# Kernel tuning notes

Measured on AMD Instinct MI355X. Metric: run time of the kernel, lower is better.

Reference implementation:

```python
"""Hybrid decoder trunk: DEPTH post-norm (DeepNorm) layers of a parallel-branch gated mixer.

Each layer:
  1. one combined input projection of the residual stream x (B,S,D) gives q/k/v columns for
     three causal token mixers plus three per-channel gate vectors:
       A differential attention (4 heads, two softmax maps per head, learned lambda,
         per-head RMSNorm, T5 relative bias),
       B stick-breaking attention (8 heads, sigmoid breaks in log space, strictly causal,
         no positional encoding),
       C dilated sliding-window attention (3 head groups x 4 heads, (window, dilation) =
         (128,1),(512,4),(2048,16), keys gathered by stride, group outputs of the same head slot
         combined by their softmax denominators, T5 relative bias);
     each branch is projected to D_MODEL, merged as sum_i sigmoid(gate_i) * branch_i, then one
     output projection; x <- LayerNorm(alpha * x + mixer(x)).
  2. squared-ReLU MLP plus gated per-layer input embedding:
     x <- LayerNorm(alpha * x + MLP(x) + sigmoid(x W_g) * (p[i] W_p)).
Inputs: x (BATCH, SEQ, D_MODEL), p (DEPTH, BATCH, SEQ, 256), stacked per-layer weights, one
relative-bias table (32, 16) shared by all layers. Output: (BATCH, SEQ, D_MODEL).
"""
import math
import jax, jax.numpy as jnp
from jax import lax
import numpy as np

D_MODEL = 1024
BATCH = 8
SEQ = 4096
DEPTH = 4

DA_HEADS = 4
DA_QK_DIM = 64
DA_V_DIM = 2 * DA_QK_DIM
SB_HEADS = 8
SB_DIM = 64
DIL_PAIRS = ((128, 1), (512, 4), (2048, 16))
DIL_GROUPS = len(DIL_PAIRS)
DIL_HEADS_PER_GROUP = 4
DIL_HEADS = DIL_GROUPS * DIL_HEADS_PER_GROUP
DIL_DIM = 128

N_BRANCHES = 3
Q_BLOCK = 128
D_FF = 4 * D_MODEL
PLE_DIM = 256
REL_BUCKETS = 32
REL_MAX_DIST = 2048
BIAS_HEADS = DA_HEADS + DIL_HEADS
DEEPNORM_ALPHA = (2 * DEPTH) ** 0.25
DEEPNORM_BETA = (8 * DEPTH) ** -0.25
LN_EPS = 1e-5
RMS_EPS = 1e-5

IN_SIZES = (
    DA_HEADS * 2 * DA_QK_DIM, DA_HEADS * 2 * DA_QK_DIM, DA_HEADS * DA_V_DIM,
    SB_HEADS * SB_DIM, SB_HEADS * SB_DIM, SB_HEADS * SB_DIM,
    DIL_HEADS * DIL_DIM, DIL_HEADS * DIL_DIM, DIL_HEADS * DIL_DIM,
    N_BRANCHES * D_MODEL,
)
VALUE_SLOTS = (2, 5, 8)
IN_COLS = sum(IN_SIZES)
DA_OUT = DA_HEADS * DA_V_DIM
SB_OUT = SB_HEADS * SB_DIM
DIL_OUT = DIL_HEADS_PER_GROUP * DIL_DIM


def _split_points():
    return [int(c) for c in np.cumsum(IN_SIZES)[:-1]]


def layer_norm(x, g, b):
    xf = x.astype(jnp.float32)
    mu = xf.mean(-1, keepdims=True)
    var = jnp.square(xf - mu).mean(-1, keepdims=True)
    return ((xf - mu) * lax.rsqrt(var + LN_EPS) * g + b).astype(x.dtype)


def rel_bucket(dist):
    """T5 causal bucket of a non-negative query-minus-key distance (int32)."""
    max_exact = REL_BUCKETS // 2
    d = jnp.maximum(dist, 0)
    log_ratio = jnp.log(jnp.maximum(d, 1).astype(jnp.float32) / max_exact) / math.log(REL_MAX_DIST / max_exact)
    large = max_exact + (log_ratio * (REL_BUCKETS - max_exact)).astype(jnp.int32)
    return jnp.where(d < max_exact, d, jnp.minimum(large, REL_BUCKETS - 1))


def diff_attention(q, k, v, lam, norm_g, bias_table, lam_init):
    """q,k: (B,S,H,2,dqk); v: (B,S,H,dv); bias_table (REL_BUCKETS,H). Returns (B,S,H*dv)."""
    B, S, H, _, d = q.shape
    nblk = S // Q_BLOCK
    scale = d ** -0.5
    q = q.transpose(0, 2, 3, 1, 4)
    k = k.transpose(0, 2, 3, 1, 4)
    vt = v.transpose(0, 2, 1, 3)
    qb = q.reshape(B, H, 2, nblk, Q_BLOCK, d).transpose(3, 0, 1, 2, 4, 5)
    k_pos = jnp.arange(S)

    def block(args):
        qi, i = args
        q_pos = i * Q_BLOCK + jnp.arange(Q_BLOCK)
        rel = q_pos[:, None] - k_pos[None, :]
        bias = bias_table[rel_bucket(rel)].transpose(2, 0, 1).astype(jnp.float32)
        logits = jnp.einsum('bhmqd,bhmkd->bhmqk', qi, k).astype(jnp.float32) * scale
        logits = jnp.where(rel >= 0, logits + bias[None, :, None], -jnp.inf)
        prob = jax.nn.softmax(logits, axis=-1)
        w = prob[:, :, 0] - lam * prob[:, :, 1]
        return jnp.einsum('bhqk,bhkd->bhqd', w.astype(vt.dtype), vt)

    o = lax.map(block, (qb, jnp.arange(nblk)))
    o = o.transpose(1, 0, 3, 2, 4).reshape(B, S, H, -1).astype(jnp.float32)
    o = o * lax.rsqrt(jnp.mean(jnp.square(o), axis=-1, keepdims=True) + RMS_EPS) * norm_g
    o = o * (1.0 - lam_init)
    return o.reshape(B, S, -1).astype(v.dtype)


def stick_breaking_attention(q, k, v):
    """q,k,v: (B,S,H,d). A[t,s] = sig(z_ts) prod_{s<j<t} (1 - sig(z_tj)), s < t. Returns (B,S,H*d)."""
    B, S, H, d = q.shape
    nblk = S // Q_BLOCK
    scale = d ** -0.5
    qb = q.reshape(B, nblk, Q_BLOCK, H, d).transpose(1, 0, 3, 2, 4)
    kt = k.transpose(0, 2, 1, 3)
    vt = v.transpose(0, 2, 1, 3)
    k_pos = jnp.arange(S)

    def block(args):
        qi, i = args
        q_pos = i * Q_BLOCK + jnp.arange(Q_BLOCK)
        before = k_pos[None, :] < q_pos[:, None]
        z = jnp.einsum('bhqd,bhkd->bhqk', qi, kt).astype(jnp.float32) * scale
        log_keep = jnp.where(before, jax.nn.log_sigmoid(-z), 0.0)
        later = lax.cumsum(log_keep, axis=3, reverse=True) - log_keep
        a = jnp.where(before, jnp.exp(jax.nn.log_sigmoid(z) + later), 0.0)
        return jnp.einsum('bhqk,bhkd->bhqd', a.astype(vt.dtype), vt)

    o = lax.map(block, (qb, jnp.arange(nblk)))
    return o.transpose(1, 0, 3, 2, 4).reshape(B, S, H * d)


def dilated_group(q, k, v, bias_table, window, dilation):
    """Causal dilated window for one head group. q,k,v: (B,S,Hg,dh).
    Query t reads t, t-d, ..., t-window. Returns output (B,S,Hg,dh) and log-denominator (B,S,Hg)."""
    B, S, H, dh = q.shape
    n = window // dilation
    L = -(-S // dilation)
    Lp = -(-L // n) * n
    nb = Lp // n

    def to_strided(a):
        a = jnp.pad(a, ((0, 0), (0, Lp * dilation - S), (0, 0), (0, 0)))
        a = a.reshape(B, Lp, dilation, H, dh).transpose(0, 2, 3, 1, 4)
        return a.reshape(B, dilation, H, nb, n, dh)

    def with_prev(a):
        prev = jnp.pad(a, ((0, 0), (0, 0), (0, 0), (1, 0), (0, 0), (0, 0)))[:, :, :, :-1]
        return jnp.concatenate([prev, a], axis=4)

    qs = to_strided(q)
    kb = with_prev(to_strided(k))
    vb = with_prev(to_strided(v))
    steps = jnp.arange(n)[:, None] + n - jnp.arange(2 * n)[None, :]
    valid_local = (steps >= 0) & (steps <= n)
    no_prev = (jnp.arange(nb)[:, None, None] == 0) & (jnp.arange(2 * n)[None, None, :] < n)
    valid = valid_local[None] & ~no_prev
    bias = bias_table[rel_bucket(steps * dilation)].transpose(2, 0, 1).astype(jnp.float32)
    logits = jnp.einsum('brhcqd,brhckd->brhcqk', qs, kb).astype(jnp.float32) * dh ** -0.5
    logits = jnp.where(valid, logits + bias[None, None, :, None], -jnp.inf)
    lse = jax.nn.logsumexp(logits, axis=-1)
    prob = jnp.exp(logits - lse[..., None])
    o = jnp.einsum('brhcqk,brhckd->brhcqd', prob.astype(vb.dtype), vb)
    o = o.reshape(B, dilation, H, Lp, dh).transpose(0, 3, 1, 2, 4).reshape(B, Lp * dilation, H, dh)[:, :S]
    lse = lse.reshape(B, dilation, H, Lp).transpose(0, 3, 1, 2).reshape(B, Lp * dilation, H)[:, :S]
    return o, lse


def dilated_attention(q, k, v, bias_table):
    """q,k,v: (B,S,G,Hg,dh); bias_table (REL_BUCKETS, G*Hg). Group outputs of the same head slot
    are combined with weights proportional to their softmax denominators. Returns (B,S,Hg*dh)."""
    B, S = q.shape[:2]
    outs, lses = [], []
    for g, (window, dilation) in enumerate(DIL_PAIRS):
        cols = bias_table[:, g * DIL_HEADS_PER_GROUP:(g + 1) * DIL_HEADS_PER_GROUP]
        o, lse = dilated_group(q[:, :, g], k[:, :, g], v[:, :, g], cols, window, dilation)
        outs.append(o)
        lses.append(lse)
    wts = jax.nn.softmax(jnp.stack(lses, axis=0), axis=0)
    o = wts[0][..., None] * outs[0] + wts[1][..., None] * outs[1] + wts[2][..., None] * outs[2]
    return o.reshape(B, S, -1).astype(q.dtype)


def mixer(x, w_in, da_lambda, da_norm, w_branch_da, w_branch_sb, w_branch_dil, w_out, rel_bias, lam_init):
    B, S, D = x.shape
    proj = x @ w_in
    (da_q, da_k, da_v, sb_q, sb_k, sb_v, dl_q, dl_k, dl_v, gates) = jnp.split(proj, _split_points(), axis=-1)
    lam_f = da_lambda.astype(jnp.float32)
    lam = jnp.exp(jnp.sum(lam_f[0] * lam_f[1])) - jnp.exp(jnp.sum(lam_f[2] * lam_f[3])) + lam_init
    o_da = diff_attention(da_q.reshape(B, S, DA_HEADS, 2, DA_QK_DIM),
                          da_k.reshape(B, S, DA_HEADS, 2, DA_QK_DIM),
                          da_v.reshape(B, S, DA_HEADS, DA_V_DIM),
                          lam, da_norm, rel_bias[:, :DA_HEADS], lam_init)
    o_sb = stick_breaking_attention(sb_q.reshape(B, S, SB_HEADS, SB_DIM),
                                    sb_k.reshape(B, S, SB_HEADS, SB_DIM),
                                    sb_v.reshape(B, S, SB_HEADS, SB_DIM))
    dil_shape = (B, S, DIL_GROUPS, DIL_HEADS_PER_GROUP, DIL_DIM)
    o_dl = dilated_attention(dl_q.reshape(dil_shape), dl_k.reshape(dil_shape), dl_v.reshape(dil_shape),
                             rel_bias[:, DA_HEADS:])
    g = jax.nn.sigmoid(gates).reshape(B, S, N_BRANCHES, D)
    merged = (g[:, :, 0] * (o_da @ w_branch_da) + g[:, :, 1] * (o_sb @ w_branch_sb)
              + g[:, :, 2] * (o_dl @ w_branch_dil))
    return merged @ w_out


def setup_inputs(seed: int = 0) -> dict:
    key = jax.random.key(seed)
    ks = jax.random.split(key, 20)
    f32 = jnp.float32
    nrm = lambda k, shape, s: jax.random.normal(k, shape, f32) * s
    col_scale = jnp.concatenate([jnp.full((s,), DEEPNORM_BETA if idx in VALUE_SLOTS else 1.0, f32)
                                 for idx, s in enumerate(IN_SIZES)])
    return {
        "x": nrm(ks[0], (BATCH, SEQ, D_MODEL), 1.0),
        "p": nrm(ks[1], (DEPTH, BATCH, SEQ, PLE_DIM), 1.0),
        "w_in": nrm(ks[2], (DEPTH, D_MODEL, IN_COLS), D_MODEL ** -0.5) * col_scale,
        "da_lambda": nrm(ks[3], (DEPTH, 4, DA_QK_DIM), 0.1),
        "da_norm": 1.0 + nrm(ks[4], (DEPTH, DA_V_DIM), 0.02),
        "w_branch_da": nrm(ks[5], (DEPTH, DA_OUT, D_MODEL), DA_OUT ** -0.5),
        "w_branch_sb": nrm(ks[6], (DEPTH, SB_OUT, D_MODEL), SB_OUT ** -0.5),
        "w_branch_dil": nrm(ks[7], (DEPTH, DIL_OUT, D_MODEL), DIL_OUT ** -0.5),
        "w_out": nrm(ks[8], (DEPTH, D_MODEL, D_MODEL), D_MODEL ** -0.5 * DEEPNORM_BETA),
        "ln1_g": 1.0 + nrm(ks[9], (DEPTH, D_MODEL), 0.02),
        "ln1_b": nrm(ks[10], (DEPTH, D_MODEL), 0.02),
        "w_up": nrm(ks[11], (DEPTH, D_MODEL, D_FF), D_MODEL ** -0.5),
        "w_down": nrm(ks[12], (DEPTH, D_FF, D_MODEL), D_FF ** -0.5 * DEEPNORM_BETA),
        "w_ple_gate": nrm(ks[13], (DEPTH, D_MODEL, D_MODEL), D_MODEL ** -0.5),
        "w_ple": nrm(ks[14], (DEPTH, PLE_DIM, D_MODEL), PLE_DIM ** -0.5 * DEEPNORM_BETA),
        "ln2_g": 1.0 + nrm(ks[15], (DEPTH, D_MODEL), 0.02),
        "ln2_b": nrm(ks[16], (DEPTH, D_MODEL), 0.02),
        "rel_bias": nrm(ks[17], (REL_BUCKETS, BIAS_HEADS), 0.3),
    }


def reference(x, p, w_in, da_lambda, da_norm, w_branch_da, w_branch_sb, w_branch_dil, w_out,
              ln1_g, ln1_b, w_up, w_down, w_ple_gate, w_ple, ln2_g, ln2_b, rel_bias):
    for i in range(DEPTH):
        lam_init = 0.8 - 0.6 * math.exp(-0.3 * i)
        m = mixer(x, w_in[i], da_lambda[i], da_norm[i], w_branch_da[i], w_branch_sb[i],
                  w_branch_dil[i], w_out[i], rel_bias, lam_init)
        x = layer_norm(DEEPNORM_ALPHA * x + m, ln1_g[i], ln1_b[i])
        hid = jax.nn.relu(x @ w_up[i])
        c = jnp.square(hid) @ w_down[i]
        ple = jax.nn.sigmoid(x @ w_ple_gate[i]) * (p[i] @ w_ple[i])
        x = layer_norm(DEEPNORM_ALPHA * x + c + ple, ln2_g[i], ln2_b[i])
    return x
```

## Files before the change

### kernel.hip

```cpp
#include <hip/hip_runtime.h>
#include <hip/hip_cooperative_groups.h>
#include <cstdio>
#include <cstdint>
#include <cmath>
namespace cg = cooperative_groups;
namespace pg8 {
#define PG8_LAS __attribute__((address_space(3)))
typedef unsigned short bf16_t;
typedef short bf16x8 __attribute__((ext_vector_type(8)));
typedef float f32x4 __attribute__((ext_vector_type(4)));
typedef unsigned u32x4 __attribute__((ext_vector_type(4)));
constexpr int BM = 256, BK = 64, HALF = 128, HTB = HALF * BK * 2  , STAGE_BYTES = 8 * HTB, NXCD = 8, WGM = 8;

__host__ __device__ __forceinline__ int lds_byte(int r, int c) { const int st = (r >> 4) * 2 + (c >> 5), rr = r & 15, cc = c & 31, ob = rr * 64 + cc * 2; return st * 1024 + (ob ^ (((ob >> 9) & 1) << 5)); }
__host__ __device__ __forceinline__ void stage_rc(int b, int& R, int& C) { const int st = b / 1024, sb = b % 1024, swz = sb ^ (((sb >> 9) & 1) << 5); R = (st >> 1) * 16 + swz / 64; C = (st & 1) * 32 + (swz % 64) / 2; }
__host__ __device__ __forceinline__ int perm32(int rho) { const int n = rho >> 4, i = rho & 15; return 8 * (i >> 2) + 4 * n + (i & 3); }

struct Unit { int pm, pn; };
struct Gemm { const bf16_t* A; const bf16_t* Bt; int M, N, K; };

struct StaticOrder {
    int nM, nN, nwg, G, c;
    __host__ __device__ void init(int M, int N, int G_, int c_) { nM = M / BM; nN = N / BM; nwg = nM * nN; G = G_; c = c_; }
    __host__ __device__ bool next(int i, Unit& u) const {
        const long L = (long)i * G + c; if (L >= nwg) return false;
        int wgid = (int)L; { const int q = nwg / NXCD, r = nwg % NXCD, xcd = wgid % NXCD, off = wgid / NXCD; wgid = (xcd < r ? xcd * (q + 1) : r * (q + 1) + (xcd - r) * q) + off; }
        const int nig = WGM * nN, gid = wgid / nig, fm = gid * WGM, gsz = (nM - fm) < WGM ? (nM - fm) : WGM;
        u.pm = fm + ((wgid % nig) % gsz); u.pn = (wgid % nig) / gsz; return true;
    }
    __device__ __forceinline__ void a_ready(const Unit&) const {}
    __device__ __forceinline__ void done(const Unit&) const {}
};

__device__ __forceinline__ unsigned cvt_pk_bf16(float lo, float hi) { unsigned r; asm volatile("v_cvt_pk_bf16_f32 %0, %1, %2" : "=v"(r) : "v"(lo), "v"(hi)); return r; }
typedef float f32x2 __attribute__((ext_vector_type(2)));
typedef unsigned u32x2 __attribute__((ext_vector_type(2)));
__device__ __forceinline__ float fsigmoid(float x) { return __builtin_amdgcn_rcpf(1.0f + __expf(-x)); }

struct EpiB {
    static constexpr bool PERM = true, AFTER_DRAIN = false;
    int mode; bf16_t* QK; bf16_t* VT; bf16_t* GT; bf16_t* HID; int Mc;
    __device__ __forceinline__ void operator()(const f32x4 (&acc)[2][2][4][2], const Unit& u, int wr, int wc, int fr, int fq) const {
        const int row0 = u.pm * BM + wr * 64 + fr; const int cl = wc * 32 + 8 * fq; const int pn = u.pn;
        int kind, dt;
        if (mode == 1) { kind = 3; dt = pn; }
        else if (pn < 12) { const int s = pn >> 1, o = pn & 1;
            if (s == 2) { kind = 1; dt = o; } else if (s == 5) { kind = 1; dt = 2 + o; } else { kind = 0; dt = (s < 2 ? s * 2 : (s - 1) * 2) + o; } }
        else if (pn < 24) { kind = 0; dt = 8 + (pn - 12); }
        else if (pn < 30) { kind = 1; dt = 4 + (pn - 24); }
        else { kind = 2; dt = pn - 30; }
        if (kind == 1) {
            const int ld = dt < 6 ? 0 : (dt < 8 ? 2 : 4);
#pragma unroll
            for (int ai = 0; ai < 2; ++ai)
#pragma unroll
                for (int m = 0; m < 4; ++m) {
                    const int t = row0 + ai * HALF + m * 16; const int s = t & 4095;
                    const int pt = (t & ~4095) + (s & ((1 << ld) - 1)) * (4096 >> ld) + (s >> ld);
#pragma unroll
                    for (int bj = 0; bj < 2; ++bj)
#pragma unroll
                        for (int n = 0; n < 2; ++n) { const f32x4 v = acc[ai][bj][m][n];
                            bf16_t* p = VT + (size_t)(dt * 256 + bj * HALF + cl + 4 * n) * Mc + pt;
                            const unsigned w0 = cvt_pk_bf16(v[0], v[1]), w1 = cvt_pk_bf16(v[2], v[3]);
                            p[0] = (bf16_t)(w0 & 0xffffu); p[(size_t)Mc] = (bf16_t)(w0 >> 16); p[2 * (size_t)Mc] = (bf16_t)(w1 & 0xffffu); p[3 * (size_t)Mc] = (bf16_t)(w1 >> 16); }
                }
            return;
        }
        bf16_t* base; int ldc;
        if (kind == 0) { base = QK; ldc = 5120; } else if (kind == 2) { base = GT; ldc = 3072; } else { base = HID; ldc = 4096; }
        base += dt * 256 + cl;
#pragma unroll
        for (int ai = 0; ai < 2; ++ai)
#pragma unroll
            for (int m = 0; m < 4; ++m) { bf16_t* rowp = base + (size_t)(row0 + ai * HALF + m * 16) * ldc;
#pragma unroll
                for (int bj = 0; bj < 2; ++bj) { f32x4 v0 = acc[ai][bj][m][0], v1 = acc[ai][bj][m][1];
                    if (kind == 2) {
#pragma unroll
                        for (int e = 0; e < 4; ++e) { v0[e] = fsigmoid(v0[e]); v1[e] = fsigmoid(v1[e]); } }
                    else if (kind == 3) {
#pragma unroll
                        for (int e = 0; e < 4; ++e) { const float a = fmaxf(v0[e], 0.f), b = fmaxf(v1[e], 0.f); v0[e] = a * a; v1[e] = b * b; } }
                    u32x4 w; w.x = cvt_pk_bf16(v0[0], v0[1]); w.y = cvt_pk_bf16(v0[2], v0[3]); w.z = cvt_pk_bf16(v1[0], v1[1]); w.w = cvt_pk_bf16(v1[2], v1[3]);
                    *(u32x4*)(rowp + bj * HALF) = w; } }
    }
};

struct EpiF {
    static constexpr bool PERM = false, AFTER_DRAIN = false;
    int mode; float* F; const float* X; float* Y; const bf16_t* GT; bf16_t* OB; int gofs; int rowoff; float alpha;
    __device__ __forceinline__ void operator()(const f32x4 (&acc)[2][2][4][2], const Unit& u, int wr, int wc, int fr, int fq) const {
        const int row0 = u.pm * BM + wr * 64 + fr; const int col0 = u.pn * BM + wc * 32 + 4 * fq;
#pragma unroll
        for (int ai = 0; ai < 2; ++ai)
#pragma unroll
            for (int m = 0; m < 4; ++m) { const int row = row0 + ai * HALF + m * 16;
#pragma unroll
                for (int bj = 0; bj < 2; ++bj)
#pragma unroll
                    for (int n = 0; n < 2; ++n) { const int col = col0 + bj * HALF + n * 16; const f32x4 v = acc[ai][bj][m][n];
                        const size_t o = (size_t)row * 1024 + col;
                        if (mode <= 2) {
                            const u32x2 gw = *(const u32x2*)(GT + (size_t)row * 3072 + gofs + col);
                            f32x4 g; g[0] = __uint_as_float(gw.x << 16); g[1] = __uint_as_float(gw.x & 0xffff0000u); g[2] = __uint_as_float(gw.y << 16); g[3] = __uint_as_float(gw.y & 0xffff0000u);
                            f32x4 r = g * v;
                            if (mode >= 1) r += *(const f32x4*)(F + o);
                            if (mode <= 1) *(f32x4*)(F + o) = r;
                            else { u32x2 w; w.x = cvt_pk_bf16(r[0], r[1]); w.y = cvt_pk_bf16(r[2], r[3]); *(u32x2*)(OB + o) = w; }
                        } else if (mode == 3) {
                            const size_t og = o + (size_t)rowoff * 1024;
                            *(f32x4*)(Y + og) = *(const f32x4*)(X + og) * alpha + v;
                        } else if (mode == 4) {
                            f32x4 r; r[0] = fsigmoid(v[0]); r[1] = fsigmoid(v[1]); r[2] = fsigmoid(v[2]); r[3] = fsigmoid(v[3]);
                            *(f32x4*)(F + o) = r;
                        } else if (mode == 5) {
                            *(f32x4*)(Y + o) = *(const f32x4*)(Y + o) * alpha + *(const f32x4*)(F + o) * v;
                        } else {
                            *(f32x4*)(Y + o) = *(const f32x4*)(Y + o) + v;
                        }
                    }
                asm volatile("" ::: "memory"); }
    }
};
template <class Epi, class Sched, bool ALIGN_EPI = false, bool SP2 = false>
__device__ __forceinline__ void gemm_phase(PG8_LAS unsigned char* lds, const Gemm g, const Sched& S, const Epi& E, const int tid_in) {
    const int tid = tid_in, wid = __builtin_amdgcn_readfirstlane(tid >> 6), lane = tid & 63, wr = wid >> 2, wc = wid & 3, fr = lane & 15, fq = lane >> 4;
    const int K = g.K, nt = K / BK;
    unsigned voffA[2], voffB[2];
#pragma unroll
    for (int i = 0; i < 2; ++i) { int R, C; stage_rc(tid * 16 + i * 8192, R, C); const int Rb = Epi::PERM ? ((R & ~31) + perm32(R & 31)) : R;
        voffA[i] = (unsigned)(R * K + C) * 2u; voffB[i] = (unsigned)(Rb * K + C) * 2u; }
    const size_t kstep = (size_t)(BK * 2);
    const size_t hstep = (size_t)HALF * K * 2;
    const size_t tstep = 2 * hstep;
    const unsigned ldsw = (unsigned)wid * 1024u;
    const int aoff = lds_byte(wr * 64 + fr, fq * 8), boff = lds_byte(wc * 32 + fr, fq * 8);
#define PG8_SA(b, h) (((b) * 2 + (h)) * HTB)
#define PG8_SB(b, h) ((4 + (b) * 2 + (h)) * HTB)
#define PG8_STAGE(bufoff, gbase, voff) do { _Pragma("unroll") for (int _i = 0; _i < 2; ++_i) \
        __builtin_amdgcn_global_load_lds((const unsigned*)((const char*)(gbase) + (voff)[_i]), (PG8_LAS unsigned*)(lds + (bufoff) + ldsw + _i * 8192), 16, 0, 0); } while (0)
#define PG8_LDA(dst, b, h) do { _Pragma("unroll") for (int m = 0; m < 4; ++m) _Pragma("unroll") for (int k = 0; k < 2; ++k) dst[m][k] = *(const PG8_LAS bf16x8*)(lds + PG8_SA(b, h) + aoff + m * 2048 + k * 1024); } while (0)
#define PG8_LDB(dst, b, h) do { _Pragma("unroll") for (int n = 0; n < 2; ++n) _Pragma("unroll") for (int k = 0; k < 2; ++k) dst[n][k] = *(const PG8_LAS bf16x8*)(lds + PG8_SB(b, h) + boff + n * 2048 + k * 1024); } while (0)
#define PG8_MMA(ai, bj, At, Bt) do { __builtin_amdgcn_s_setprio(1); _Pragma("unroll") for (int m = 0; m < 4; ++m) _Pragma("unroll") for (int n = 0; n < 2; ++n) _Pragma("unroll") for (int k = 0; k < 2; ++k) \
        acc[ai][bj][m][n] = __builtin_amdgcn_mfma_f32_16x16x32_bf16(Bt[n][k], At[m][k], acc[ai][bj][m][n], 0, 0, 0); __builtin_amdgcn_s_setprio(0); } while (0)
#define PG8_WAIT_V(n) asm volatile("s_waitcnt vmcnt(" #n ")" ::: "memory")
#define PG8_WAIT_L(n) asm volatile("s_waitcnt lgkmcnt(" #n ")" ::: "memory")
#define PG8_BAR __builtin_amdgcn_s_barrier()
#define PG8_SCHED __builtin_amdgcn_sched_barrier(0)
    Unit cur, nxt; int ui = 0;
    if (!S.next(0, cur)) return;
    f32x4 acc[2][2][4][2];
#pragma unroll
    for (int a = 0; a < 2; ++a)
#pragma unroll
        for (int b = 0; b < 2; ++b)
#pragma unroll
            for (int m = 0; m < 4; ++m)
#pragma unroll
                for (int n = 0; n < 2; ++n) acc[a][b][m][n] = (f32x4){0.f, 0.f, 0.f, 0.f};
    bf16x8 At[4][2], B0[2][2], B1[2][2];
    const char* cA = (const char*)g.A + (size_t)cur.pm * tstep; const char* cB = (const char*)g.Bt + (size_t)cur.pn * tstep;
    S.a_ready(cur);
    if constexpr (SP2) {
        PG8_STAGE(PG8_SB(0, 0), cB, voffB); PG8_STAGE(PG8_SB(0, 1), cB + hstep, voffB); PG8_STAGE(PG8_SA(0, 0), cA, voffA); PG8_STAGE(PG8_SA(0, 1), cA + hstep, voffA);
        if (wr == 1) PG8_BAR;
        PG8_WAIT_V(2); PG8_BAR;
        PG8_STAGE(PG8_SB(1, 0), cB + kstep, voffB); PG8_STAGE(PG8_SA(1, 0), cA + kstep, voffA); PG8_STAGE(PG8_SB(1, 1), cB + hstep + kstep, voffB);
        PG8_WAIT_V(6); PG8_BAR;
    } else {
        PG8_STAGE(PG8_SB(0, 0), cB, voffB); PG8_STAGE(PG8_SA(0, 0), cA, voffA); PG8_STAGE(PG8_SB(0, 1), cB + hstep, voffB); PG8_STAGE(PG8_SA(0, 1), cA + hstep, voffA);
        if (wr == 1) PG8_BAR;
        PG8_WAIT_V(4); PG8_BAR;
        PG8_STAGE(PG8_SB(1, 0), cB + kstep, voffB); PG8_STAGE(PG8_SA(1, 0), cA + kstep, voffA); PG8_STAGE(PG8_SB(1, 1), cB + hstep + kstep, voffB);
        PG8_WAIT_V(6); PG8_BAR;
    }
    for (;;) {
        const bool has_next = S.next(ui + 1, nxt);
        const char* nA = has_next ? (const char*)g.A + (size_t)nxt.pm * tstep : cA; const char* nB = has_next ? (const char*)g.Bt + (size_t)nxt.pn * tstep : cB;
        for (int t = 0; t < nt; t += 2) {
            const bool last = (t == nt - 2);
            const char* a1 = cA + (size_t)(t + 1) * kstep;
            const char* a2 = last ? nA : cA + (size_t)(t + 2) * kstep; const char* b2 = last ? nB : cB + (size_t)(t + 2) * kstep;
            const char* a3 = a2 + kstep; const char* b3 = b2 + kstep;
            if (last && has_next) S.a_ready(nxt);
            if constexpr (SP2) {
            PG8_LDB(B0, 0, 0); PG8_LDB(B1, 0, 1); PG8_SCHED; PG8_LDA(At, 0, 0); PG8_STAGE(PG8_SA(1, 1), a1 + hstep, voffA);
            PG8_WAIT_V(8); PG8_WAIT_L(0); PG8_BAR; PG8_MMA(0, 0, At, B0); PG8_MMA(0, 1, At, B1); PG8_BAR; PG8_SCHED;
            PG8_LDA(At, 0, 1); PG8_STAGE(PG8_SB(0, 0), b2, voffB); PG8_STAGE(PG8_SB(0, 1), b2 + hstep, voffB); PG8_STAGE(PG8_SA(0, 0), a2, voffA);
            PG8_WAIT_V(8); PG8_WAIT_L(0); PG8_BAR; PG8_MMA(1, 0, At, B0); PG8_MMA(1, 1, At, B1); PG8_BAR; PG8_SCHED;
            PG8_LDB(B0, 1, 0); PG8_LDB(B1, 1, 1); PG8_SCHED; PG8_LDA(At, 1, 0); PG8_STAGE(PG8_SA(0, 1), a2 + hstep, voffA);
            PG8_WAIT_V(8); PG8_WAIT_L(0); PG8_BAR; PG8_MMA(0, 0, At, B0); PG8_MMA(0, 1, At, B1); PG8_BAR; PG8_SCHED;
            PG8_LDA(At, 1, 1); PG8_STAGE(PG8_SB(1, 0), b3, voffB); PG8_STAGE(PG8_SB(1, 1), b3 + hstep, voffB); PG8_STAGE(PG8_SA(1, 0), a3, voffA);
            PG8_WAIT_V(8); PG8_WAIT_L(0); PG8_BAR; PG8_MMA(1, 0, At, B0); PG8_MMA(1, 1, At, B1); PG8_BAR; PG8_SCHED;
            } else {
            PG8_LDB(B0, 0, 0); PG8_SCHED; PG8_LDA(At, 0, 0); PG8_STAGE(PG8_SA(1, 1), a1 + hstep, voffA);
            PG8_WAIT_L(8); PG8_BAR; PG8_WAIT_L(0); PG8_MMA(0, 0, At, B0); PG8_BAR; PG8_SCHED;
            PG8_LDB(B1, 0, 1); PG8_STAGE(PG8_SB(0, 0), b2, voffB);
            PG8_BAR; PG8_WAIT_L(0); PG8_MMA(0, 1, At, B1); PG8_BAR;
            PG8_LDA(At, 0, 1); PG8_STAGE(PG8_SA(0, 0), a2, voffA);
            PG8_BAR; PG8_WAIT_L(0); PG8_MMA(1, 0, At, B0); PG8_BAR; PG8_SCHED;
            PG8_STAGE(PG8_SB(0, 1), b2 + hstep, voffB);
            PG8_WAIT_V(6); PG8_BAR; PG8_MMA(1, 1, At, B1); PG8_BAR;
            PG8_LDB(B0, 1, 0); PG8_SCHED; PG8_LDA(At, 1, 0); PG8_STAGE(PG8_SA(0, 1), a2 + hstep, voffA);
            PG8_WAIT_L(8); PG8_BAR; PG8_WAIT_L(0); PG8_MMA(0, 0, At, B0); PG8_BAR; PG8_SCHED;
            PG8_LDB(B1, 1, 1); PG8_STAGE(PG8_SB(1, 0), b3, voffB);
            PG8_BAR; PG8_WAIT_L(0); PG8_MMA(0, 1, At, B1); PG8_BAR;
            PG8_LDA(At, 1, 1); PG8_STAGE(PG8_SA(1, 0), a3, voffA);
            PG8_BAR; PG8_WAIT_L(0); PG8_MMA(1, 0, At, B0); PG8_BAR; PG8_SCHED;
            PG8_STAGE(PG8_SB(1, 1), b3 + hstep, voffB);
            PG8_WAIT_V(6); PG8_BAR; PG8_MMA(1, 1, At, B1); PG8_BAR;
            }
        }
        if constexpr (ALIGN_EPI) { if (wr == 0) PG8_BAR; }
        if constexpr (!Epi::AFTER_DRAIN) { E(acc, cur, wr, wc, fr, fq); S.done(cur); }
        if (!has_next) break;
#pragma unroll
        for (int a = 0; a < 2; ++a)
#pragma unroll
            for (int b = 0; b < 2; ++b)
#pragma unroll
                for (int m = 0; m < 4; ++m)
#pragma unroll
                    for (int n = 0; n < 2; ++n) acc[a][b][m][n] = (f32x4){0.f, 0.f, 0.f, 0.f};
        cur = nxt; cA = nA; cB = nB; ++ui;
        if constexpr (ALIGN_EPI) { if (wr == 1) PG8_BAR; }
    }
    PG8_WAIT_V(0);
    if constexpr (!ALIGN_EPI) { if (wr == 0) PG8_BAR; }
    PG8_BAR;
    if constexpr (Epi::AFTER_DRAIN) { E.fused(acc, cur, wr, wc, fr, fq, lds, wid, lane); S.done(cur); }
#undef PG8_SA
#undef PG8_SB
#undef PG8_STAGE
#undef PG8_LDA
#undef PG8_LDB
#undef PG8_MMA
#undef PG8_WAIT_V
#undef PG8_WAIT_L
#undef PG8_BAR
#undef PG8_SCHED
}
}
namespace att {
#define LAS __attribute__((address_space(3)))
typedef unsigned short bf16_t;
typedef short bf16x8 __attribute__((ext_vector_type(8)));
typedef float f32x16 __attribute__((ext_vector_type(16)));
typedef float f32x4 __attribute__((ext_vector_type(4)));
typedef unsigned u32x4 __attribute__((ext_vector_type(4)));
typedef unsigned u32x2 __attribute__((ext_vector_type(2)));
constexpr float LOG2E = 1.4426950408889634f;
constexpr float NEG = -1.0e30f;
constexpr int LDQK = 5120;
__device__ __forceinline__ f32x16 mfma(bf16x8 a, bf16x8 b, f32x16 c) { return __builtin_amdgcn_mfma_f32_32x32x16_bf16(a, b, c, 0, 0, 0); }
__device__ __forceinline__ bf16x8 ld16(const bf16_t* p) { return *(const bf16x8*)p; }
__device__ __forceinline__ unsigned cvtpk(float lo, float hi) { typedef float f2 __attribute__((ext_vector_type(2))); typedef __bf16 b2 __attribute__((ext_vector_type(2))); f2 v = {lo, hi}; b2 b = __builtin_convertvector(v, b2); return __builtin_bit_cast(unsigned, b); }
__device__ __forceinline__ bf16x8 pack8(float a0, float a1, float a2, float a3, float a4, float a5, float a6, float a7) {
    u32x4 w; w.x = cvtpk(a0, a1); w.y = cvtpk(a2, a3); w.z = cvtpk(a4, a5); w.w = cvtpk(a6, a7); return __builtin_bit_cast(bf16x8, w); }
__device__ __forceinline__ float ex2(float x) { return __builtin_amdgcn_exp2f(x); }
__device__ __forceinline__ float lg2(float x) { return __builtin_amdgcn_logf(x); }
__device__ __forceinline__ int kperm(int m) { return ((m >> 4) << 4) | (((m >> 2) & 1) << 3) | (((m >> 3) & 1) << 2) | (m & 3); }
__device__ __forceinline__ int rel_bucket(int d) { if (d < 16) return d; const float lr = logf((float)d / 16.0f) / 4.852030263919617f; const int large = 16 + (int)(lr * 16.0f); return large < 31 ? large : 31; }
__device__ __forceinline__ float wsum(float v) {
#pragma unroll
    for (int o = 1; o < 64; o <<= 1) v += __shfl_xor(v, o);
    return v; }
#define KL(r, hi) (16 * ((r) >> 3) + 8 * (hi) + ((r) & 7))

constexpr int KROW = 272, VROW = 144, KBUF = 64 * KROW, VBUF = 128 * VROW;
__device__ __forceinline__ void attnA_unit(LAS unsigned char* lds, const bf16_t* QK, const bf16_t* VT, bf16_t* ODA, int Mc, int b, int h, int p,
                                           const float* lam4, const float* normg, const float* relb, float lam_init, int tid, int wave, int lane) {
    LAS float* tbl = (LAS float*)lds;
    LAS unsigned char* Kb = lds + 16384; LAS unsigned char* Vb = lds + 16384 + 2 * KBUF;
    __syncthreads();
    for (int d = tid; d < 4096; d += 512) tbl[d] = relb[rel_bucket(d) * 16 + h] * LOG2E;
    const float s0 = wsum(lam4[lane] * lam4[64 + lane]), s1 = wsum(lam4[128 + lane] * lam4[192 + lane]);
    const float lam = expf(s0) - expf(s1) + lam_init;
    const int hi = lane >> 5, ql = lane & 31;
    const int sb = (wave < 4) ? (4 * p + wave) : (4 * (31 - p) + 3 - (wave - 4));
    const int qpos = sb * 32 + ql;
    const size_t tokbase = (size_t)b * 4096;
    const float SC = 0.125f * LOG2E;
    const int NT = 64 - 2 * p;
    const bf16_t* qrow = QK + (tokbase + qpos) * LDQK + h * 128 + hi * 8;
    bf16x8 qf[2][4];
#pragma unroll
    for (int mp = 0; mp < 2; ++mp)
#pragma unroll
        for (int st = 0; st < 4; ++st) qf[mp][st] = ld16(qrow + mp * 64 + st * 16);
    const bf16_t* kg = QK + (tokbase + (tid >> 4)) * LDQK + 512 + h * 128 + (tid & 15) * 8;
    const int kl_off = (tid >> 4) * KROW + (tid & 15) * 16;
    const bf16_t* vg = VT + (size_t)(h * 128 + (tid >> 3)) * Mc + tokbase + (tid & 7) * 8;
    const int vl_off = (tid >> 3) * VROW + (tid & 7) * 16;
    const int ka_off = kperm(ql) * KROW + hi * 16, va_off = ql * VROW + hi * 16;
    bf16x8 kp0, kp1, vp0, vp1;
    kp0 = ld16(kg); kp1 = ld16(kg + (size_t)32 * LDQK);
    *(LAS bf16x8*)(Kb + kl_off) = kp0; *(LAS bf16x8*)(Kb + kl_off + 32 * KROW) = kp1;
    __syncthreads();
    float mx[2] = {NEG, NEG}, sm[2] = {0.f, 0.f};
    for (int jt = 0; jt < NT; ++jt) {
        const LAS unsigned char* kb = Kb + (jt & 1) * KBUF;
        const bool more = jt + 1 < NT;
        if (more) { const bf16_t* g2 = kg + (size_t)(64 * (jt + 1)) * LDQK; kp0 = ld16(g2); kp1 = ld16(g2 + (size_t)32 * LDQK); }
#pragma unroll
        for (int hf = 0; hf < 2; ++hf) {
            const int kt = 2 * jt + hf;
            if (kt <= sb) {
                const LAS unsigned char* kr = kb + ka_off + hf * 32 * KROW;
                const int dbase = qpos - kt * 32 - 8 * hi;
                float bias[16];
#pragma unroll
                for (int r = 0; r < 16; ++r) { const int d = dbase - (r & 7) - 16 * (r >> 3); bias[r] = tbl[d > 0 ? d : 0]; }
#pragma unroll
                for (int mp = 0; mp < 2; ++mp) {
                    f32x16 s = {0.f, 0.f, 0.f, 0.f, 0.f, 0.f, 0.f, 0.f, 0.f, 0.f, 0.f, 0.f, 0.f, 0.f, 0.f, 0.f};
#pragma unroll
                    for (int st = 0; st < 4; ++st) s = mfma(*(const LAS bf16x8*)(kr + mp * 128 + st * 32), qf[mp][st], s);
                    float mt = NEG;
#pragma unroll
                    for (int r = 0; r < 16; ++r) { const int d = dbase - (r & 7) - 16 * (r >> 3); const float v = d >= 0 ? s[r] * SC + bias[r] : NEG; s[r] = v; mt = fmaxf(mt, v); }
                    const float mn = fmaxf(mx[mp], mt); float a = 0.f;
#pragma unroll
                    for (int r = 0; r < 16; ++r) a += ex2(s[r] - mn);
                    sm[mp] = sm[mp] * ex2(mx[mp] - mn) + a; mx[mp] = mn;
                }
            }
        }
        if (more) { LAS unsigned char* kn = Kb + ((jt + 1) & 1) * KBUF; *(LAS bf16x8*)(kn + kl_off) = kp0; *(LAS bf16x8*)(kn + kl_off + 32 * KROW) = kp1; }
        __syncthreads();
    }
    float Mf[2], iL[2];
#pragma unroll
    for (int mp = 0; mp < 2; ++mp) { const float mo = __shfl_xor(mx[mp], 32), so = __shfl_xor(sm[mp], 32); const float M = fmaxf(mx[mp], mo);
        const float L = sm[mp] * ex2(mx[mp] - M) + so * ex2(mo - M); Mf[mp] = M; iL[mp] = 1.0f / L; }
    const float c0 = iL[0], c1 = lam * iL[1];
    f32x16 O[4];
#pragma unroll
    for (int k = 0; k < 4; ++k) O[k] = (f32x16){0.f, 0.f, 0.f, 0.f, 0.f, 0.f, 0.f, 0.f, 0.f, 0.f, 0.f, 0.f, 0.f, 0.f, 0.f, 0.f};
    kp0 = ld16(kg); kp1 = ld16(kg + (size_t)32 * LDQK); vp0 = ld16(vg); vp1 = ld16(vg + (size_t)64 * Mc);
    *(LAS bf16x8*)(Kb + kl_off) = kp0; *(LAS bf16x8*)(Kb + kl_off + 32 * KROW) = kp1;
    *(LAS bf16x8*)(Vb + vl_off) = vp0; *(LAS bf16x8*)(Vb + vl_off + 64 * VROW) = vp1;
    __syncthreads();
    for (int jt = 0; jt < NT; ++jt) {
        const LAS unsigned char* kb = Kb + (jt & 1) * KBUF; const LAS unsigned char* vb = Vb + (jt & 1) * VBUF;
        const bool more = jt + 1 < NT;
        if (more) { const bf16_t* g2 = kg + (size_t)(64 * (jt + 1)) * LDQK; kp0 = ld16(g2); kp1 = ld16(g2 + (size_t)32 * LDQK);
                    const bf16_t* g3 = vg + 64 * (jt + 1); vp0 = ld16(g3); vp1 = ld16(g3 + (size_t)64 * Mc); }
#pragma unroll
        for (int hf = 0; hf < 2; ++hf) {
            const int kt = 2 * jt + hf;
            if (kt <= sb) {
                const LAS unsigned char* kr = kb + ka_off + hf * 32 * KROW;
                const int dbase = qpos - kt * 32 - 8 * hi;
                f32x16 s0v = {0.f, 0.f, 0.f, 0.f, 0.f, 0.f, 0.f, 0.f, 0.f, 0.f, 0.f, 0.f, 0.f, 0.f, 0.f, 0.f}, s1v = s0v;
#pragma unroll
                for (int st = 0; st < 4; ++st) { s0v = mfma(*(const LAS bf16x8*)(kr + st * 32), qf[0][st], s0v); s1v = mfma(*(const LAS bf16x8*)(kr + 128 + st * 32), qf[1][st], s1v); }
                float w[16];
#pragma unroll
                for (int r = 0; r < 16; ++r) { const int d = dbase - (r & 7) - 16 * (r >> 3); const float bb = tbl[d > 0 ? d : 0];
                    const float e0 = ex2(s0v[r] * SC + bb - Mf[0]), e1 = ex2(s1v[r] * SC + bb - Mf[1]);
                    w[r] = d >= 0 ? (e0 * c0 - e1 * c1) : 0.f; }
                const bf16x8 pb0 = pack8(w[0], w[1], w[2], w[3], w[4], w[5], w[6], w[7]), pb1 = pack8(w[8], w[9], w[10], w[11], w[12], w[13], w[14], w[15]);
                const LAS unsigned char* vr = vb + va_off + hf * 64;
#pragma unroll
                for (int k = 0; k < 4; ++k) { O[k] = mfma(*(const LAS bf16x8*)(vr + k * 32 * VROW), pb0, O[k]); O[k] = mfma(*(const LAS bf16x8*)(vr + k * 32 * VROW + 32), pb1, O[k]); }
            }
        }
        if (more) { LAS unsigned char* kn = Kb + ((jt + 1) & 1) * KBUF; LAS unsigned char* vn = Vb + ((jt + 1) & 1) * VBUF;
            *(LAS bf16x8*)(kn + kl_off) = kp0; *(LAS bf16x8*)(kn + kl_off + 32 * KROW) = kp1; *(LAS bf16x8*)(vn + vl_off) = vp0; *(LAS bf16x8*)(vn + vl_off + 64 * VROW) = vp1; }
        __syncthreads();
    }
    float ss = 0.f;
#pragma unroll
    for (int k = 0; k < 4; ++k)
#pragma unroll
        for (int r = 0; r < 16; ++r) ss += O[k][r] * O[k][r];
    ss += __shfl_xor(ss, 32);
    const float rs = (1.0f / sqrtf(ss * (1.0f / 128.0f) + 1e-5f)) * (1.0f - lam_init);
    bf16_t* orow = ODA + (tokbase + qpos) * 512 + h * 128 + 4 * hi;
#pragma unroll
    for (int k = 0; k < 4; ++k)
#pragma unroll
        for (int rr = 0; rr < 4; ++rr) { const int dv = 32 * k + 8 * rr; const f32x4 g = *(const f32x4*)(normg + dv + 4 * hi);
            u32x2 o; o.x = cvtpk(O[k][4 * rr] * rs * g[0], O[k][4 * rr + 1] * rs * g[1]); o.y = cvtpk(O[k][4 * rr + 2] * rs * g[2], O[k][4 * rr + 3] * rs * g[3]);
            *(u32x2*)(orow + dv) = o; }
}

__device__ __forceinline__ void attnB_unit(const bf16_t* QK, const bf16_t* VT, bf16_t* OSB, int Mc, int b, int h, int qb, int wave, int lane) {
    const int hi = lane >> 5, ql = lane & 31;
    const int sb = qb * 8 + wave; const int qpos = sb * 32 + ql;
    const size_t tokbase = (size_t)b * 4096;
    const float SC = 0.125f * LOG2E;
    const bf16_t* qrow = QK + (tokbase + qpos) * LDQK + 1024 + h * 64 + hi * 8;
    bf16x8 qf[4];
#pragma unroll
    for (int st = 0; st < 4; ++st) qf[st] = ld16(qrow + st * 16);
    const bf16_t* kbase = QK + (tokbase + kperm(ql)) * LDQK + 1536 + h * 64 + hi * 8;
    const bf16_t* vbase = VT + (size_t)(512 + h * 64 + ql) * Mc + tokbase + 8 * hi;
    f32x16 O[2];
#pragma unroll
    for (int k = 0; k < 2; ++k) O[k] = (f32x16){0.f, 0.f, 0.f, 0.f, 0.f, 0.f, 0.f, 0.f, 0.f, 0.f, 0.f, 0.f, 0.f, 0.f, 0.f, 0.f};
    float carry = 0.f;
    for (int j = sb; j >= 0; --j) {
        const bf16_t* kr = kbase + (size_t)(j * 32) * LDQK;
        f32x16 s = {0.f, 0.f, 0.f, 0.f, 0.f, 0.f, 0.f, 0.f, 0.f, 0.f, 0.f, 0.f, 0.f, 0.f, 0.f, 0.f};
#pragma unroll
        for (int st = 0; st < 4; ++st) s = mfma(ld16(kr + st * 16), qf[st], s);
        const int dbase = qpos - j * 32 - 8 * hi;
        float lk[16], zz[16];
#pragma unroll
        for (int r = 0; r < 16; ++r) { const int d = dbase - (r & 7) - 16 * (r >> 3); const float z2 = s[r] * SC;
            const float sp = fmaxf(z2, 0.f) + lg2(1.0f + ex2(-fabsf(z2)));
            lk[r] = d > 0 ? -sp : 0.f; zz[r] = d > 0 ? z2 : NEG; }
        float sf[16]; float T0 = 0.f, T1 = 0.f;
#pragma unroll
        for (int r = 7; r >= 0; --r) { sf[r] = T0; T0 += lk[r]; }
#pragma unroll
        for (int r = 15; r >= 8; --r) { sf[r] = T1; T1 += lk[r]; }
        const float P0 = __shfl_xor(T0, 32), P1 = __shfl_xor(T1, 32);
        const float add0 = carry + (hi == 0 ? (P0 + T1 + P1) : (P1 + T1));
        const float add1 = carry + (hi == 0 ? P1 : 0.f);
        float a[16];
#pragma unroll
        for (int r = 0; r < 16; ++r) a[r] = ex2(zz[r] + lk[r] + sf[r] + (r < 8 ? add0 : add1));
        const bf16x8 pb0 = pack8(a[0], a[1], a[2], a[3], a[4], a[5], a[6], a[7]), pb1 = pack8(a[8], a[9], a[10], a[11], a[12], a[13], a[14], a[15]);
        const bf16_t* vr = vbase + j * 32;
#pragma unroll
        for (int k = 0; k < 2; ++k) { O[k] = mfma(ld16(vr + (size_t)(k * 32) * Mc), pb0, O[k]); O[k] = mfma(ld16(vr + (size_t)(k * 32) * Mc + 16), pb1, O[k]); }
        carry += (T0 + T1) + (P0 + P1);
        if (__all(carry < -160.0f)) break;
    }
    bf16_t* orow = OSB + (tokbase + qpos) * 512 + h * 64 + 4 * hi;
#pragma unroll
    for (int k = 0; k < 2; ++k)
#pragma unroll
        for (int rr = 0; rr < 4; ++rr) { u32x2 o; o.x = cvtpk(O[k][4 * rr], O[k][4 * rr + 1]); o.y = cvtpk(O[k][4 * rr + 2], O[k][4 * rr + 3]); *(u32x2*)(orow + 32 * k + 8 * rr) = o; }
}

__device__ __forceinline__ void attnC_unit(LAS float* tblC, const bf16_t* QK, const bf16_t* VT, float* SCR, float* LSE, bf16_t* ODL, int Mc, int b, int hh, int R,
                                           const float* relb, int tid, int wave, int lane) {
    __syncthreads();
    for (int i = tid; i < 3 * 129; i += 512) { const int g = i / 129, j = i - g * 129; tblC[g * 132 + j] = relb[rel_bucket(j << (2 * g)) * 16 + 4 + g * 4 + hh] * LOG2E; }
    __syncthreads();
    const int hi = lane >> 5, ql = lane & 31;
    const size_t tokbase = (size_t)b * 4096;
    const float SC = 0.08838834764831845f * LOG2E;
#pragma unroll 1
    for (int g = 0; g < 3; ++g) {
        const int ld = 2 * g, nmb = 16 >> ld;
#pragma unroll 1
        for (int tt = 0; tt < 2; ++tt) {
            const int t = wave * 2 + tt; const int res = t / nmb, mb = t - res * nmb;
            const int m0 = R * (512 >> ld) + 32 * mb;
            const int token = ((m0 + ql) << ld) + res;
            const bf16_t* qrow = QK + (tokbase + token) * LDQK + 2048 + g * 512 + hh * 128 + hi * 8;
            bf16x8 qf[8];
#pragma unroll
            for (int st = 0; st < 8; ++st) qf[st] = ld16(qrow + st * 16);
            f32x16 S[5];
            float mt = NEG;
#pragma unroll
            for (int jt = 0; jt < 5; ++jt) {
                const int mt0 = m0 - 128 + 32 * jt;
                f32x16 s = {0.f, 0.f, 0.f, 0.f, 0.f, 0.f, 0.f, 0.f, 0.f, 0.f, 0.f, 0.f, 0.f, 0.f, 0.f, 0.f};
                if (mt0 >= 0) {
                    const int ktok = ((mt0 + kperm(ql)) << ld) + res;
                    const bf16_t* kr = QK + (tokbase + ktok) * LDQK + 3584 + g * 512 + hh * 128 + hi * 8;
#pragma unroll
                    for (int st = 0; st < 8; ++st) s = mfma(ld16(kr + st * 16), qf[st], s);
                }
#pragma unroll
                for (int r = 0; r < 16; ++r) { const int jd = 128 - 32 * jt + ql - KL(r, hi);
                    const bool ok = (mt0 >= 0) && (jd >= 0) && (jd <= 128);
                    const float v = ok ? s[r] * SC + tblC[g * 132 + (jd < 0 ? 0 : (jd > 128 ? 128 : jd))] : NEG; s[r] = v; mt = fmaxf(mt, v); }
                S[jt] = s;
                asm volatile("" ::: "memory");
            }
            const float M = fmaxf(mt, __shfl_xor(mt, 32));
            float L = 0.f;
#pragma unroll
            for (int jt = 0; jt < 5; ++jt)
#pragma unroll
                for (int r = 0; r < 16; ++r) { const float e = ex2(S[jt][r] - M); S[jt][r] = e; L += e; }
            L += __shfl_xor(L, 32);
            const float iL = 1.0f / L;
            f32x16 O[4];
#pragma unroll
            for (int k = 0; k < 4; ++k) O[k] = (f32x16){0.f, 0.f, 0.f, 0.f, 0.f, 0.f, 0.f, 0.f, 0.f, 0.f, 0.f, 0.f, 0.f, 0.f, 0.f, 0.f};
            const bf16_t* vbase = VT + (size_t)(1024 + g * 512 + hh * 128 + ql) * Mc + tokbase + res * (4096 >> ld) + 8 * hi;
#pragma unroll
            for (int jt = 0; jt < 5; ++jt) {
                const int mt0 = m0 - 128 + 32 * jt;
                if (mt0 >= 0) {
                    const bf16x8 pb0 = pack8(S[jt][0] * iL, S[jt][1] * iL, S[jt][2] * iL, S[jt][3] * iL, S[jt][4] * iL, S[jt][5] * iL, S[jt][6] * iL, S[jt][7] * iL);
                    const bf16x8 pb1 = pack8(S[jt][8] * iL, S[jt][9] * iL, S[jt][10] * iL, S[jt][11] * iL, S[jt][12] * iL, S[jt][13] * iL, S[jt][14] * iL, S[jt][15] * iL);
                    const bf16_t* vr = vbase + mt0;
#pragma unroll
                    for (int k = 0; k < 4; ++k) { O[k] = mfma(ld16(vr + (size_t)(k * 32) * Mc), pb0, O[k]); O[k] = mfma(ld16(vr + (size_t)(k * 32) * Mc + 16), pb1, O[k]); }
                }
                asm volatile("" ::: "memory");
            }
            float lse = M + lg2(L);
            float* srow = SCR + (tokbase + token) * 512 + hh * 128 + 4 * hi;
            float* lp = LSE + (tokbase + token) * 4 + hh;
            if (g > 0) {
                const float lo = *lp; const float mxl = fmaxf(lo, lse);
                const float ea = ex2(lo - mxl), eb = ex2(lse - mxl); const float inv = 1.0f / (ea + eb);
                const float wa = ea * inv, wb = eb * inv; lse = mxl + lg2(ea + eb);
#pragma unroll
                for (int k = 0; k < 4; ++k)
#pragma unroll
                    for (int rr = 0; rr < 4; ++rr) { const f32x4 old = *(const f32x4*)(srow + 32 * k + 8 * rr);
#pragma unroll
                        for (int e = 0; e < 4; ++e) O[k][4 * rr + e] = wa * old[e] + wb * O[k][4 * rr + e]; }
            }
            if (g < 2) {
#pragma unroll
                for (int k = 0; k < 4; ++k)
#pragma unroll
                    for (int rr = 0; rr < 4; ++rr) *(f32x4*)(srow + 32 * k + 8 * rr) = (f32x4){O[k][4 * rr], O[k][4 * rr + 1], O[k][4 * rr + 2], O[k][4 * rr + 3]};
                if (hi == 0) *lp = lse;
            } else {
                bf16_t* orow = ODL + (tokbase + token) * 512 + hh * 128 + 4 * hi;
#pragma unroll
                for (int k = 0; k < 4; ++k)
#pragma unroll
                    for (int rr = 0; rr < 4; ++rr) { u32x2 o; o.x = cvtpk(O[k][4 * rr], O[k][4 * rr + 1]); o.y = cvtpk(O[k][4 * rr + 2], O[k][4 * rr + 3]); *(u32x2*)(orow + 32 * k + 8 * rr) = o; }
            }
        }
        if (g < 2) __syncthreads();
    }
}
}
constexpr int MTOK = 32768, DM = 1024, DFF = 4096, NPROJ = 10752, MC = 16384, NLAYER = 4;
constexpr size_t MiB = 1u << 20;
constexpr size_t WS_WIN = 1 * MiB, WS_WBR = 22 * MiB, WS_WOUT = 25 * MiB, WS_WUP = 27 * MiB, WS_WDOWN = 35 * MiB, WS_WG = 43 * MiB, WS_WP = 45 * MiB;
constexpr size_t WS_PB = 46 * MiB, WS_XB = 62 * MiB, WS_QK = 126 * MiB, WS_VT = 286 * MiB, WS_GT = 366 * MiB, WS_HID = 126 * MiB;
constexpr size_t WS_ODA = 462 * MiB, WS_OSB = 478 * MiB, WS_ODL = 494 * MiB, WS_SCR = 510 * MiB, WS_LSE = 542 * MiB, WS_MF = 543 * MiB, WS_MRG = 607 * MiB, WS_TMP = 462 * MiB, WS_END = 639 * MiB;
constexpr int LDS_BYTES = 143360;
constexpr float ALPHA = 1.681792830507429f;
typedef unsigned short bf16;
typedef unsigned v4u __attribute__((ext_vector_type(4)));
typedef float f32x4 __attribute__((ext_vector_type(4)));
__device__ __forceinline__ unsigned pk2(float lo, float hi) { return pg8::cvt_pk_bf16(lo, hi); }
__device__ __forceinline__ float wave_sum(float v) {
#pragma unroll
    for (int o = 1; o < 64; o <<= 1) v += __shfl_xor(v, o);
    return v; }
__device__ __forceinline__ void transpose_item(const float* W, int K, int N, bf16* WT, LAS float* scr, int item, int lane) {
    const int nblk = N / 32, kb = item / nblk, nb = item - kb * nblk, k0 = 64 * kb, n0 = 32 * nb;
#pragma unroll 8
    for (int i = 0; i < 32; ++i) { const int kk = 2 * i + (lane >> 5); scr[kk * 33 + (lane & 31)] = W[(size_t)(k0 + kk) * N + n0 + (lane & 31)]; }
    asm volatile("s_waitcnt lgkmcnt(0)" ::: "memory");
    const int c = lane & 7;
#pragma unroll
    for (int j = 0; j < 4; ++j) { const int n = (lane >> 3) + 8 * j; const LAS float* s = scr + (8 * c) * 33 + n;
        v4u o; o.x = pk2(s[0 * 33], s[1 * 33]); o.y = pk2(s[2 * 33], s[3 * 33]); o.z = pk2(s[4 * 33], s[5 * 33]); o.w = pk2(s[6 * 33], s[7 * 33]);
        *(v4u*)(WT + (size_t)(n0 + n) * K + k0 + 8 * c) = o; }
    asm volatile("s_waitcnt lgkmcnt(0)" ::: "memory");
}
struct Args { const float* in[18]; float* out; unsigned char* ws; };
constexpr int PTAB_OFF = 131072 + 4096;
__device__ __forceinline__ const float* ldptr(LAS unsigned char* lds, int i) {
    const unsigned long long v = ((LAS unsigned long long*)(lds + PTAB_OFF))[i];
    const unsigned lo = __builtin_amdgcn_readfirstlane((unsigned)v), hi = __builtin_amdgcn_readfirstlane((unsigned)(v >> 32));
    return (const float*)(((unsigned long long)hi << 32) | lo); }
__device__ __forceinline__ void convert_layer(unsigned char* ws, int layer, LAS unsigned char* lds, int gw, int NGW, int wave, int lane) {
    LAS float* scr = (LAS float*)(lds + wave * 16384);
    constexpr int I_IN = 16 * 336, I_BR = 8 * 32, I_O = 16 * 32, I_UP = 16 * 128, I_DN = 64 * 32, I_G = 16 * 32, I_P = 4 * 32;
    constexpr int NIT = I_IN + 3 * I_BR + I_O + I_UP + I_DN + I_G + I_P;
    for (int it = gw; it < NIT; it += NGW) {
        int r = it;
        if (r < I_IN) { transpose_item(ldptr(lds, 2) + (size_t)layer * 1024 * NPROJ, 1024, NPROJ, (bf16*)(ws + WS_WIN), scr, r, lane); continue; } r -= I_IN;
        if (r < 3 * I_BR) { const int br = r / I_BR; transpose_item(ldptr(lds, 5 + br) + (size_t)layer * 512 * 1024, 512, 1024, (bf16*)(ws + WS_WBR) + (size_t)br * 1024 * 512, scr, r - br * I_BR, lane); continue; } r -= 3 * I_BR;
        if (r < I_O) { transpose_item(ldptr(lds, 8) + (size_t)layer * 1024 * 1024, 1024, 1024, (bf16*)(ws + WS_WOUT), scr, r, lane); continue; } r -= I_O;
        if (r < I_UP) { transpose_item(ldptr(lds, 11) + (size_t)layer * 1024 * 4096, 1024, 4096, (bf16*)(ws + WS_WUP), scr, r, lane); continue; } r -= I_UP;
        if (r < I_DN) { transpose_item(ldptr(lds, 12) + (size_t)layer * 4096 * 1024, 4096, 1024, (bf16*)(ws + WS_WDOWN), scr, r, lane); continue; } r -= I_DN;
        if (r < I_G) { transpose_item(ldptr(lds, 13) + (size_t)layer * 1024 * 1024, 1024, 1024, (bf16*)(ws + WS_WG), scr, r, lane); continue; } r -= I_G;
        transpose_item(ldptr(lds, 14) + (size_t)layer * 256 * 1024, 256, 1024, (bf16*)(ws + WS_WP), scr, r, lane);
    }
    const float* ps = ldptr(lds, 1) + (size_t)layer * MTOK * 256; bf16* pd = (bf16*)(ws + WS_PB);
    for (size_t i = (size_t)gw * 64 + lane; i < (size_t)MTOK * 256 / 8; i += (size_t)NGW * 64) {
        const f32x4 u = *(const f32x4*)(ps + i * 8), v = *(const f32x4*)(ps + i * 8 + 4);
        v4u o; o.x = pk2(u[0], u[1]); o.y = pk2(u[2], u[3]); o.z = pk2(v[0], v[1]); o.w = pk2(v[2], v[3]); *(v4u*)(pd + i * 8) = o; }
}
__device__ __forceinline__ void ln_pass(float* Y, bf16* XB, const float* g, const float* bt, int gw, int NGW, int lane) {
    for (int m = gw; m < MTOK; m += NGW) {
        f32x4* yr = (f32x4*)(Y + (size_t)m * DM) + lane;
        f32x4 v[4]; float s = 0.f;
#pragma unroll
        for (int j = 0; j < 4; ++j) { v[j] = yr[64 * j]; s += (v[j][0] + v[j][1]) + (v[j][2] + v[j][3]); }
        const float mean = wave_sum(s) * (1.f / DM); float s2 = 0.f;
#pragma unroll
        for (int j = 0; j < 4; ++j) { v[j] = v[j] - mean; s2 += (v[j][0] * v[j][0] + v[j][1] * v[j][1]) + (v[j][2] * v[j][2] + v[j][3] * v[j][3]); }
        const float rstd = 1.f / sqrtf(wave_sum(s2) * (1.f / DM) + 1e-5f);
        unsigned long long* o8 = (unsigned long long*)(XB + (size_t)m * DM) + lane;
#pragma unroll
        for (int j = 0; j < 4; ++j) { const f32x4 gv = ((const f32x4*)g)[lane + 64 * j], bv = ((const f32x4*)bt)[lane + 64 * j];
            const f32x4 o = v[j] * rstd * gv + bv; yr[64 * j] = o;
            o8[64 * j] = (unsigned long long)pk2(o[0], o[1]) | ((unsigned long long)pk2(o[2], o[3]) << 32); }
    }
}

__global__ void __launch_bounds__(512, 2) mk_fwd(Args a) {
    extern __shared__ __attribute__((aligned(16))) unsigned char lds_raw[];
    LAS unsigned char* lds = (LAS unsigned char*)lds_raw;
    cg::grid_group grid = cg::this_grid();
    const int tid0 = threadIdx.x;
    const int G = gridDim.x, bid0 = blockIdx.x;
    const int NGW = G * 8;
    if (tid0 == 0) { LAS unsigned long long* pt = (LAS unsigned long long*)(lds + PTAB_OFF);
#pragma unroll
        for (int i = 0; i < 18; ++i) pt[i] = (unsigned long long)a.in[i]; }
    __syncthreads();
    { const int lane = tid0 & 63, wave = __builtin_amdgcn_readfirstlane(tid0 >> 6), gw = bid0 * 8 + wave; unsigned char* ws = a.ws; bf16* XB = (bf16*)(ws + WS_XB);
      convert_layer(ws, 0, lds, gw, NGW, wave, lane);
      const float* xs = ldptr(lds, 0);
      for (size_t i = (size_t)gw * 64 + lane; i < (size_t)MTOK * DM / 8; i += (size_t)NGW * 64) {
          const f32x4 u = *(const f32x4*)(xs + i * 8), v = *(const f32x4*)(xs + i * 8 + 4);
          v4u o; o.x = pk2(u[0], u[1]); o.y = pk2(u[2], u[3]); o.z = pk2(v[0], v[1]); o.w = pk2(v[2], v[3]); *(v4u*)(XB + i * 8) = o; } }
    grid.sync();
#ifdef PROBE_ATT2
    int rep = 0;
#endif
    for (int step = 0; step < NLAYER * 18; ++step) {
        const int layer = step / 18, s = step - layer * 18;
        int tid = tid0; asm volatile("" : "+v"(tid));
        const int lane = tid & 63, wave = __builtin_amdgcn_readfirstlane(tid >> 6);
        int bid = bid0; asm volatile("" : "+s"(bid));
        const int gw = bid * 8 + wave;
        unsigned char* ws = a.ws; asm volatile("" : "+s"(ws));
        float* outp = a.out; asm volatile("" : "+s"(outp));
        bf16* XB = (bf16*)(ws + WS_XB);
        int kind = 3; bool sync = true;
        pg8::Gemm g{nullptr, nullptr, 0, 0, 0};
        pg8::EpiB EB{0, (bf16*)(ws + WS_QK), (bf16*)(ws + WS_VT), (bf16*)(ws + WS_GT), (bf16*)(ws + WS_HID), MC};
        pg8::EpiF EF{0, nullptr, nullptr, outp, (const bf16*)(ws + WS_GT), (bf16*)(ws + WS_MRG), 0, 0, ALPHA};
        int chunk = 0;
        if (s < 12) {
            chunk = s / 6; const int k = s - chunk * 6;
            if (k == 0) { kind = 0; g = pg8::Gemm{XB + (size_t)chunk * MC * DM, (const bf16*)(ws + WS_WIN), MC, NPROJ, DM}; EB.mode = 0; }
            else if (k == 1) { kind = 2; }
            else if (k <= 4) { kind = 1; const int br = k - 2; sync = (k == 4);
                g = pg8::Gemm{(const bf16*)(ws + WS_ODA + (size_t)br * 16 * MiB), (const bf16*)(ws + WS_WBR) + (size_t)br * 1024 * 512, MC, DM, 512};
                EF.mode = br; EF.F = (float*)(ws + WS_MF); EF.gofs = br * 1024; }
            else { kind = 1; sync = (chunk == 1);
                g = pg8::Gemm{(const bf16*)(ws + WS_MRG), (const bf16*)(ws + WS_WOUT), MC, DM, DM};
                EF.mode = 3; EF.X = (layer == 0) ? ldptr(lds, 0) : outp; EF.rowoff = chunk * MC; }
        } else if (s == 12) { kind = 3; }
        else if (s == 13) { kind = 0; sync = false; g = pg8::Gemm{XB, (const bf16*)(ws + WS_WUP), MTOK, DFF, DM}; EB.mode = 1; }
        else if (s == 14) { kind = 1; sync = false; g = pg8::Gemm{XB, (const bf16*)(ws + WS_WG), MTOK, DM, DM}; EF.mode = 4; EF.F = (float*)(ws + WS_TMP); }
        else if (s == 15) { kind = 1; g = pg8::Gemm{(const bf16*)(ws + WS_PB), (const bf16*)(ws + WS_WP), MTOK, DM, 256}; EF.mode = 5; EF.F = (float*)(ws + WS_TMP); }
        else if (s == 16) { kind = 1; g = pg8::Gemm{(const bf16*)(ws + WS_HID), (const bf16*)(ws + WS_WDOWN), MTOK, DM, DFF}; EF.mode = 6; }
        else { kind = 4; }

#ifndef NO_GEMMB
        if (kind == 0) { pg8::StaticOrder S; S.init(g.M, g.N, G, bid); pg8::gemm_phase<pg8::EpiB, pg8::StaticOrder, true, true>(lds, g, S, EB, tid); }
#else
        if (0) {}
#endif
#ifndef NO_GEMMF
        else if (kind == 1) { pg8::StaticOrder S; S.init(g.M, g.N, G, bid); pg8::gemm_phase<pg8::EpiF, pg8::StaticOrder, true, true>(lds, g, S, EF, tid); }
#endif
#ifndef NO_ATT
        else if (kind == 2) {
            const bf16* QK = (const bf16*)(ws + WS_QK); const bf16* VT = (const bf16*)(ws + WS_VT);
            const float lam_init = 0.8f - 0.6f * expf(-0.3f * (float)layer);
#ifndef NO_A
            for (int u = bid; u < 256; u += G)
                att::attnA_unit(lds, QK, VT, (bf16*)(ws + WS_ODA), MC, u >> 6, (u >> 4) & 3, u & 15, ldptr(lds, 3) + layer * 256, ldptr(lds, 4) + layer * 128, ldptr(lds, 17), lam_init, tid, wave, lane);
#endif
#ifndef NO_C
            for (int u = bid; u < 128; u += G)
                att::attnC_unit((LAS float*)(lds + 126976), QK, VT, (float*)(ws + WS_SCR), (float*)(ws + WS_LSE), (bf16*)(ws + WS_ODL), MC, u >> 5, (u >> 3) & 3, u & 7, ldptr(lds, 17), tid, wave, lane);
#endif
#ifndef NO_B
            if (G > 128) { if (bid >= 128) for (int u = bid - 128; u < 512; u += G - 128) att::attnB_unit(QK, VT, (bf16*)(ws + WS_OSB), MC, u >> 7, (u >> 4) & 7, u & 15, wave, lane); }
            else for (int u = bid; u < 512; u += G) att::attnB_unit(QK, VT, (bf16*)(ws + WS_OSB), MC, u >> 7, (u >> 4) & 7, u & 15, wave, lane);
#endif
        }
#endif
        else if (kind == 3) { ln_pass(outp, XB, ldptr(lds, 9) + layer * DM, ldptr(lds, 10) + layer * DM, gw, NGW, lane); }
        else { ln_pass(outp, XB, ldptr(lds, 15) + layer * DM, ldptr(lds, 16) + layer * DM, gw, NGW, lane);
               if (layer + 1 < NLAYER) convert_layer(ws, layer + 1, lds, gw, NGW, wave, lane); }
#ifdef PROBE_ATT2
        if (kind == 2) { if (rep == 0) { rep = 1; --step; sync = false; } else rep = 0; }
#endif
        if (sync && step + 1 < NLAYER * 18) { grid.sync();
#ifdef PROBE_SYNC2
            grid.sync();
#endif
        }
    }
}

extern "C" void kernel_launch(void* const* d_in, const int* in_sizes, int n_in, void* d_out, int out_size, void* d_ws, size_t ws_size, hipStream_t stream) {
    static int grid = 0;
    if (grid == 0) {
        if (n_in != 18 || out_size != MTOK * DM || ws_size < WS_END) { fprintf(stderr, "kernel_launch: unexpected shapes (n_in %d out %d ws %zu)\n", n_in, out_size, ws_size); grid = -1; return; }
        int dev = 0, cus = 0, per_cu = 0;
        (void)hipGetDevice(&dev); (void)hipDeviceGetAttribute(&cus, hipDeviceAttributeMultiprocessorCount, dev);
        if (hipFuncSetAttribute((const void*)mk_fwd, hipFuncAttributeMaxDynamicSharedMemorySize, LDS_BYTES) != hipSuccess) { fprintf(stderr, "hipFuncSetAttribute failed\n"); grid = -1; return; }
        if (hipOccupancyMaxActiveBlocksPerMultiprocessor(&per_cu, (const void*)mk_fwd, 512, LDS_BYTES) != hipSuccess || per_cu < 1) { fprintf(stderr, "occupancy query says %d\n", per_cu); per_cu = 1; }
        (void)hipGetLastError();
        grid = cus;
    }
    if (grid < 0) return;
    Args a{};
    for (int i = 0; i < 18; ++i) a.in[i] = (const float*)d_in[i];
    a.out = (float*)d_out; a.ws = (unsigned char*)d_ws;
    void* args[] = {&a};
    hipError_t e = hipLaunchCooperativeKernel((const void*)mk_fwd, dim3(grid), dim3(512), args, LDS_BYTES, stream);
    if (e != hipSuccess) fprintf(stderr, "cooperative launch failed: %s (grid %d)\n", hipGetErrorString(e), grid);
}
```

Before: 13.25 ms.

## Replace grid.sync with hierarchical XCD barrier and streamline attention kernels

Replaces the cooperative-groups grid.sync between phases with a custom two-level barrier that counts arrivals per XCD, then across XCDs. It uses relaxed atomics plus spin/sleep and a timeout escape. Attention A gets a padded bias table that removes per-element clamping, merges the two softmax passes per tile, and computes lambda from an LDS reduction instead of wave shuffles. Attention C's two-pass softmax becomes a single-pass online softmax that skips fully masked tiles. Several cross-half shuffles are swapped for permlane32_swap or ds_bpermute. The custom barrier risks hangs or ordering bugs, and the timeout path could silently break synchronization.

```diff
diff --git a/kernel.hip b/kernel.hip
--- a/kernel.hip
+++ b/kernel.hip
@@ -262,21 +262,25 @@
 __device__ __forceinline__ float lg2(float x) { return __builtin_amdgcn_logf(x); }
 __device__ __forceinline__ int kperm(int m) { return ((m >> 4) << 4) | (((m >> 2) & 1) << 3) | (((m >> 3) & 1) << 2) | (m & 3); }
 __device__ __forceinline__ int rel_bucket(int d) { if (d < 16) return d; const float lr = logf((float)d / 16.0f) / 4.852030263919617f; const int large = 16 + (int)(lr * 16.0f); return large < 31 ? large : 31; }
-__device__ __forceinline__ float wsum(float v) {
-#pragma unroll
-    for (int o = 1; o < 64; o <<= 1) v += __shfl_xor(v, o);
-    return v; }
+__device__ __forceinline__ float xchg32(float x, int hi) { const auto rr = __builtin_amdgcn_permlane32_swap(__float_as_uint(x), __float_as_uint(x), false, false); return __uint_as_float(hi ? rr[0] : rr[1]); }
 #define KL(r, hi) (16 * ((r) >> 3) + 8 * (hi) + ((r) & 7))
 
+#ifndef FAST1
+#define FAST1 1
+#endif
+#ifndef FAST2
+#define FAST2 1
+#endif
 constexpr int KROW = 272, VROW = 144, KBUF = 64 * KROW, VBUF = 128 * VROW;
 __device__ __forceinline__ void attnA_unit(LAS unsigned char* lds, const bf16_t* QK, const bf16_t* VT, bf16_t* ODA, int Mc, int b, int h, int p,
                                            const float* lam4, const float* normg, const float* relb, float lam_init, int tid, int wave, int lane) {
     LAS float* tbl = (LAS float*)lds;
-    LAS unsigned char* Kb = lds + 16384; LAS unsigned char* Vb = lds + 16384 + 2 * KBUF;
+    LAS unsigned char* Kb = lds + 16640; LAS unsigned char* Vb = lds + 16640 + 2 * KBUF;
+    asm volatile("" : "+v"(tid), "+v"(lane));
+    LAS float* red = (LAS float*)(lds + 129024);
     __syncthreads();
-    for (int d = tid; d < 4096; d += 512) tbl[d] = relb[rel_bucket(d) * 16 + h] * LOG2E;
-    const float s0 = wsum(lam4[lane] * lam4[64 + lane]), s1 = wsum(lam4[128 + lane] * lam4[192 + lane]);
-    const float lam = expf(s0) - expf(s1) + lam_init;
+    for (int d = tid; d < 4096 + 32; d += 512) tbl[d] = d < 32 ? 0.f : relb[rel_bucket(d - 32) * 16 + h] * LOG2E;
+    if (tid < 128) red[tid] = lam4[(tid & 63) + 2 * (tid & 64)] * lam4[64 + (tid & 63) + 2 * (tid & 64)];
     const int hi = lane >> 5, ql = lane & 31;
     const int sb = (wave < 4) ? (4 * p + wave) : (4 * (31 - p) + 3 - (wave - 4));
     const int qpos = sb * 32 + ql;
@@ -303,28 +307,26 @@
         const LAS unsigned char* kb = Kb + (jt & 1) * KBUF;
         const bool more = jt + 1 < NT;
         if (more) { const bf16_t* g2 = kg + (size_t)(64 * (jt + 1)) * LDQK; kp0 = ld16(g2); kp1 = ld16(g2 + (size_t)32 * LDQK); }
-#pragma unroll
-        for (int hf = 0; hf < 2; ++hf) {
-            const int kt = 2 * jt + hf;
-            if (kt <= sb) {
+        if (2 * jt <= sb) {
+#pragma unroll
+            for (int hf = 0; hf < 2; ++hf) {
                 const LAS unsigned char* kr = kb + ka_off + hf * 32 * KROW;
-                const int dbase = qpos - kt * 32 - 8 * hi;
-                float bias[16];
-#pragma unroll
-                for (int r = 0; r < 16; ++r) { const int d = dbase - (r & 7) - 16 * (r >> 3); bias[r] = tbl[d > 0 ? d : 0]; }
-#pragma unroll
-                for (int mp = 0; mp < 2; ++mp) {
-                    f32x16 s = {0.f, 0.f, 0.f, 0.f, 0.f, 0.f, 0.f, 0.f, 0.f, 0.f, 0.f, 0.f, 0.f, 0.f, 0.f, 0.f};
+                const int dbase = qpos - (2 * jt + hf) * 32 - 8 * hi;
+                const LAS float* tp = tbl + (dbase + 32 - 23);
+                f32x16 S[2];
+#pragma unroll
+                for (int mp = 0; mp < 2; ++mp) { f32x16 s = {0.f, 0.f, 0.f, 0.f, 0.f, 0.f, 0.f, 0.f, 0.f, 0.f, 0.f, 0.f, 0.f, 0.f, 0.f, 0.f};
 #pragma unroll
                     for (int st = 0; st < 4; ++st) s = mfma(*(const LAS bf16x8*)(kr + mp * 128 + st * 32), qf[mp][st], s);
-                    float mt = NEG;
-#pragma unroll
-                    for (int r = 0; r < 16; ++r) { const int d = dbase - (r & 7) - 16 * (r >> 3); const float v = d >= 0 ? s[r] * SC + bias[r] : NEG; s[r] = v; mt = fmaxf(mt, v); }
-                    const float mn = fmaxf(mx[mp], mt); float a = 0.f;
-#pragma unroll
-                    for (int r = 0; r < 16; ++r) a += ex2(s[r] - mn);
-                    sm[mp] = sm[mp] * ex2(mx[mp] - mn) + a; mx[mp] = mn;
-                }
+                    S[mp] = s; }
+                float mt0 = NEG, mt1 = NEG;
+#pragma unroll
+                for (int r = 0; r < 16; ++r) { const int c = (r & 7) + 16 * (r >> 3); const float bb = tp[23 - c]; const bool ok = c <= dbase;
+                    const float v0 = ok ? S[0][r] * SC + bb : NEG, v1 = ok ? S[1][r] * SC + bb : NEG; S[0][r] = v0; S[1][r] = v1; mt0 = fmaxf(mt0, v0); mt1 = fmaxf(mt1, v1); }
+                const float mn0 = fmaxf(mx[0], mt0), mn1 = fmaxf(mx[1], mt1); float a0 = 0.f, a1 = 0.f;
+#pragma unroll
+                for (int r = 0; r < 16; ++r) { a0 += ex2(S[0][r] - mn0); a1 += ex2(S[1][r] - mn1); }
+                sm[0] = sm[0] * ex2(mx[0] - mn0) + a0; mx[0] = mn0; sm[1] = sm[1] * ex2(mx[1] - mn1) + a1; mx[1] = mn1;
             }
         }
         if (more) { LAS unsigned char* kn = Kb + ((jt + 1) & 1) * KBUF; *(LAS bf16x8*)(kn + kl_off) = kp0; *(LAS bf16x8*)(kn + kl_off + 32 * KROW) = kp1; }
@@ -332,8 +334,12 @@
     }
     float Mf[2], iL[2];
 #pragma unroll
-    for (int mp = 0; mp < 2; ++mp) { const float mo = __shfl_xor(mx[mp], 32), so = __shfl_xor(sm[mp], 32); const float M = fmaxf(mx[mp], mo);
+    for (int mp = 0; mp < 2; ++mp) { const float mo = xchg32(mx[mp], hi), so = xchg32(sm[mp], hi); const float M = fmaxf(mx[mp], mo);
         const float L = sm[mp] * ex2(mx[mp] - M) + so * ex2(mo - M); Mf[mp] = M; iL[mp] = 1.0f / L; }
+    float s0 = 0.f, s1 = 0.f;
+#pragma unroll 8
+    for (int i = 0; i < 64; ++i) { s0 += red[i]; s1 += red[64 + i]; }
+    const float lam = expf(s0) - expf(s1) + lam_init;
     const float c0 = iL[0], c1 = lam * iL[1];
     f32x16 O[4];
 #pragma unroll
@@ -347,20 +353,20 @@
         const bool more = jt + 1 < NT;
         if (more) { const bf16_t* g2 = kg + (size_t)(64 * (jt + 1)) * LDQK; kp0 = ld16(g2); kp1 = ld16(g2 + (size_t)32 * LDQK);
                     const bf16_t* g3 = vg + 64 * (jt + 1); vp0 = ld16(g3); vp1 = ld16(g3 + (size_t)64 * Mc); }
-#pragma unroll
-        for (int hf = 0; hf < 2; ++hf) {
-            const int kt = 2 * jt + hf;
-            if (kt <= sb) {
+        if (2 * jt <= sb) {
+#pragma unroll
+            for (int hf = 0; hf < 2; ++hf) {
                 const LAS unsigned char* kr = kb + ka_off + hf * 32 * KROW;
-                const int dbase = qpos - kt * 32 - 8 * hi;
+                const int dbase = qpos - (2 * jt + hf) * 32 - 8 * hi;
+                const LAS float* tp = tbl + (dbase + 32 - 23);
                 f32x16 s0v = {0.f, 0.f, 0.f, 0.f, 0.f, 0.f, 0.f, 0.f, 0.f, 0.f, 0.f, 0.f, 0.f, 0.f, 0.f, 0.f}, s1v = s0v;
 #pragma unroll
                 for (int st = 0; st < 4; ++st) { s0v = mfma(*(const LAS bf16x8*)(kr + st * 32), qf[0][st], s0v); s1v = mfma(*(const LAS bf16x8*)(kr + 128 + st * 32), qf[1][st], s1v); }
                 float w[16];
 #pragma unroll
-                for (int r = 0; r < 16; ++r) { const int d = dbase - (r & 7) - 16 * (r >> 3); const float bb = tbl[d > 0 ? d : 0];
-                    const float e0 = ex2(s0v[r] * SC + bb - Mf[0]), e1 = ex2(s1v[r] * SC + bb - Mf[1]);
-                    w[r] = d >= 0 ? (e0 * c0 - e1 * c1) : 0.f; }
+                for (int r = 0; r < 16; ++r) { const int c = (r & 7) + 16 * (r >> 3); const float bb = tp[23 - c];
+                    const float e0 = ex2(s0v[r] * SC + (bb - Mf[0])), e1 = ex2(s1v[r] * SC + (bb - Mf[1]));
+                    w[r] = c <= dbase ? (e0 * c0 - e1 * c1) : 0.f; }
                 const bf16x8 pb0 = pack8(w[0], w[1], w[2], w[3], w[4], w[5], w[6], w[7]), pb1 = pack8(w[8], w[9], w[10], w[11], w[12], w[13], w[14], w[15]);
                 const LAS unsigned char* vr = vb + va_off + hf * 64;
 #pragma unroll
@@ -376,7 +382,7 @@
     for (int k = 0; k < 4; ++k)
 #pragma unroll
         for (int r = 0; r < 16; ++r) ss += O[k][r] * O[k][r];
-    ss += __shfl_xor(ss, 32);
+    ss += xchg32(ss, hi);
     const float rs = (1.0f / sqrtf(ss * (1.0f / 128.0f) + 1e-5f)) * (1.0f - lam_init);
     bf16_t* orow = ODA + (tokbase + qpos) * 512 + h * 128 + 4 * hi;
 #pragma unroll
@@ -388,6 +394,7 @@
 }
 
 __device__ __forceinline__ void attnB_unit(const bf16_t* QK, const bf16_t* VT, bf16_t* OSB, int Mc, int b, int h, int qb, int wave, int lane) {
+    asm volatile("" : "+v"(lane));
     const int hi = lane >> 5, ql = lane & 31;
     const int sb = qb * 8 + wave; const int qpos = sb * 32 + ql;
     const size_t tokbase = (size_t)b * 4096;
@@ -418,7 +425,7 @@
         for (int r = 7; r >= 0; --r) { sf[r] = T0; T0 += lk[r]; }
 #pragma unroll
         for (int r = 15; r >= 8; --r) { sf[r] = T1; T1 += lk[r]; }
-        const float P0 = __shfl_xor(T0, 32), P1 = __shfl_xor(T1, 32);
+        const float P0 = xchg32(T0, hi), P1 = xchg32(T1, hi);
         const float add0 = carry + (hi == 0 ? (P0 + T1 + P1) : (P1 + T1));
         const float add1 = carry + (hi == 0 ? P1 : 0.f);
         float a[16];
@@ -440,6 +447,7 @@
 
 __device__ __forceinline__ void attnC_unit(LAS float* tblC, const bf16_t* QK, const bf16_t* VT, float* SCR, float* LSE, bf16_t* ODL, int Mc, int b, int hh, int R,
                                            const float* relb, int tid, int wave, int lane) {
+    asm volatile("" : "+v"(tid), "+v"(lane));
     __syncthreads();
     for (int i = tid; i < 3 * 129; i += 512) { const int g = i / 129, j = i - g * 129; tblC[g * 132 + j] = relb[rel_bucket(j << (2 * g)) * 16 + 4 + g * 4 + hh] * LOG2E; }
     __syncthreads();
@@ -458,49 +466,48 @@
             bf16x8 qf[8];
 #pragma unroll
             for (int st = 0; st < 8; ++st) qf[st] = ld16(qrow + st * 16);
-            f32x16 S[5];
-            float mt = NEG;
-#pragma unroll
-            for (int jt = 0; jt < 5; ++jt) {
+            f32x16 O[4];
+#pragma unroll
+            for (int k = 0; k < 4; ++k) O[k] = (f32x16){0.f, 0.f, 0.f, 0.f, 0.f, 0.f, 0.f, 0.f, 0.f, 0.f, 0.f, 0.f, 0.f, 0.f, 0.f, 0.f};
+            const bf16_t* kbase = QK + (tokbase + res) * LDQK + 3584 + g * 512 + hh * 128 + hi * 8;
+            const bf16_t* vbase = VT + (size_t)(1024 + g * 512 + hh * 128 + ql) * Mc + tokbase + res * (4096 >> ld) + 8 * hi;
+            const LAS float* tg = tblC + g * 132;
+            float M = NEG, Ll = 0.f;
+            const int jt0 = m0 >= 128 ? 0 : ((128 - m0) >> 5);
+#pragma unroll 1
+            for (int jt = jt0; jt < 5; ++jt) {
                 const int mt0 = m0 - 128 + 32 * jt;
+                const bf16_t* kr = kbase + ((size_t)(mt0 + kperm(ql)) << ld) * LDQK;
                 f32x16 s = {0.f, 0.f, 0.f, 0.f, 0.f, 0.f, 0.f, 0.f, 0.f, 0.f, 0.f, 0.f, 0.f, 0.f, 0.f, 0.f};
-                if (mt0 >= 0) {
-                    const int ktok = ((mt0 + kperm(ql)) << ld) + res;
-                    const bf16_t* kr = QK + (tokbase + ktok) * LDQK + 3584 + g * 512 + hh * 128 + hi * 8;
-#pragma unroll
-                    for (int st = 0; st < 8; ++st) s = mfma(ld16(kr + st * 16), qf[st], s);
-                }
-#pragma unroll
-                for (int r = 0; r < 16; ++r) { const int jd = 128 - 32 * jt + ql - KL(r, hi);
-                    const bool ok = (mt0 >= 0) && (jd >= 0) && (jd <= 128);
-                    const float v = ok ? s[r] * SC + tblC[g * 132 + (jd < 0 ? 0 : (jd > 128 ? 128 : jd))] : NEG; s[r] = v; mt = fmaxf(mt, v); }
-                S[jt] = s;
-                asm volatile("" ::: "memory");
+#pragma unroll
+                for (int st = 0; st < 8; ++st) s = mfma(ld16(kr + st * 16), qf[st], s);
+                const int jb = 128 - 32 * jt + ql - 8 * hi;
+                float mt = NEG;
+#pragma unroll
+                for (int r = 0; r < 16; ++r) { const int jd = jb - ((r & 7) + 16 * (r >> 3));
+                    const bool ok = (jd >= 0) && (jd <= 128);
+                    const float v = ok ? s[r] * SC + tg[jd < 0 ? 0 : (jd > 128 ? 128 : jd)] : NEG; s[r] = v; mt = fmaxf(mt, v); }
+                mt = fmaxf(mt, xchg32(mt, hi));
+                const float mn = fmaxf(M, mt), al = ex2(M - mn); M = mn;
+                float a = 0.f;
+#pragma unroll
+                for (int r = 0; r < 16; ++r) { const float e = ex2(s[r] - mn); s[r] = e; a += e; }
+                Ll = Ll * al + a;
+#pragma unroll
+                for (int k = 0; k < 4; ++k)
+#pragma unroll
+                    for (int r = 0; r < 16; ++r) O[k][r] *= al;
+                const bf16x8 pb0 = pack8(s[0], s[1], s[2], s[3], s[4], s[5], s[6], s[7]), pb1 = pack8(s[8], s[9], s[10], s[11], s[12], s[13], s[14], s[15]);
+                const bf16_t* vr = vbase + mt0;
+#pragma unroll
+                for (int k = 0; k < 4; ++k) { O[k] = mfma(ld16(vr + (size_t)(k * 32) * Mc), pb0, O[k]); O[k] = mfma(ld16(vr + (size_t)(k * 32) * Mc + 16), pb1, O[k]); }
             }
-            const float M = fmaxf(mt, __shfl_xor(mt, 32));
-            float L = 0.f;
-#pragma unroll
-            for (int jt = 0; jt < 5; ++jt)
-#pragma unroll
-                for (int r = 0; r < 16; ++r) { const float e = ex2(S[jt][r] - M); S[jt][r] = e; L += e; }
-            L += __shfl_xor(L, 32);
-            const float iL = 1.0f / L;
-            f32x16 O[4];
-#pragma unroll
-            for (int k = 0; k < 4; ++k) O[k] = (f32x16){0.f, 0.f, 0.f, 0.f, 0.f, 0.f, 0.f, 0.f, 0.f, 0.f, 0.f, 0.f, 0.f, 0.f, 0.f, 0.f};
-            const bf16_t* vbase = VT + (size_t)(1024 + g * 512 + hh * 128 + ql) * Mc + tokbase + res * (4096 >> ld) + 8 * hi;
-#pragma unroll
-            for (int jt = 0; jt < 5; ++jt) {
-                const int mt0 = m0 - 128 + 32 * jt;
-                if (mt0 >= 0) {
-                    const bf16x8 pb0 = pack8(S[jt][0] * iL, S[jt][1] * iL, S[jt][2] * iL, S[jt][3] * iL, S[jt][4] * iL, S[jt][5] * iL, S[jt][6] * iL, S[jt][7] * iL);
-                    const bf16x8 pb1 = pack8(S[jt][8] * iL, S[jt][9] * iL, S[jt][10] * iL, S[jt][11] * iL, S[jt][12] * iL, S[jt][13] * iL, S[jt][14] * iL, S[jt][15] * iL);
-                    const bf16_t* vr = vbase + mt0;
-#pragma unroll
-                    for (int k = 0; k < 4; ++k) { O[k] = mfma(ld16(vr + (size_t)(k * 32) * Mc), pb0, O[k]); O[k] = mfma(ld16(vr + (size_t)(k * 32) * Mc + 16), pb1, O[k]); }
-                }
-                asm volatile("" ::: "memory");
-            }
+            const float L = Ll + xchg32(Ll, hi);
+            { const float iL = 1.0f / L;
+#pragma unroll
+              for (int k = 0; k < 4; ++k)
+#pragma unroll
+                for (int r = 0; r < 16; ++r) O[k][r] *= iL; }
             float lse = M + lg2(L);
             float* srow = SCR + (tokbase + token) * 512 + hh * 128 + 4 * hi;
             float* lp = LSE + (tokbase + token) * 4 + hh;
@@ -544,9 +551,9 @@
 typedef unsigned v4u __attribute__((ext_vector_type(4)));
 typedef float f32x4 __attribute__((ext_vector_type(4)));
 __device__ __forceinline__ unsigned pk2(float lo, float hi) { return pg8::cvt_pk_bf16(lo, hi); }
-__device__ __forceinline__ float wave_sum(float v) {
-#pragma unroll
-    for (int o = 1; o < 64; o <<= 1) v += __shfl_xor(v, o);
+__device__ __forceinline__ float wave_sum(float v, int lane) {
+#pragma unroll
+    for (int o = 1; o < 64; o <<= 1) v += __int_as_float(__builtin_amdgcn_ds_bpermute((lane ^ o) << 2, __float_as_int(v)));
     return v; }
 __device__ __forceinline__ void transpose_item(const float* W, int K, int N, bf16* WT, LAS float* scr, int item, int lane) {
     const int nblk = N / 32, kb = item / nblk, nb = item - kb * nblk, k0 = 64 * kb, n0 = 32 * nb;
@@ -560,6 +567,74 @@
         *(v4u*)(WT + (size_t)(n0 + n) * K + k0 + 8 * c) = o; }
     asm volatile("s_waitcnt lgkmcnt(0)" ::: "memory");
 }
+#define XB_TMO      128
+#define XB_XCNT(j)  (256  + 64 * (j))
+#define XB_XSUB(j)  (1280 + 64 * (j))
+#define XB_XGEN(j)  (2304 + 64 * (j))
+#define XB_TOP      3328
+#define XB_TOPGEN   3392
+#define XCD_BAR_WORDS 3456
+#define XB_SPIN_CAP (1u << 18)
+
+__device__ __forceinline__ unsigned xb_ld(unsigned* p)              { return __hip_atomic_load(p, __ATOMIC_RELAXED, __HIP_MEMORY_SCOPE_AGENT); }
+__device__ __forceinline__ unsigned xb_add(unsigned* p, unsigned v) { return __hip_atomic_fetch_add(p, v, __ATOMIC_RELAXED, __HIP_MEMORY_SCOPE_AGENT); }
+__device__ __forceinline__ unsigned xb_xcc_id() { return (unsigned)__builtin_amdgcn_s_getreg((3 << 11) | 20) & 0xFu; }
+#define XB_SPIN(cond, bar) do { unsigned _sp = 0; while (cond) { __builtin_amdgcn_s_sleep(1); \
+    if ((++_sp & 255u) == 0u) { if (xb_ld(&(bar)[XB_TMO])) break; if (_sp > XB_SPIN_CAP) { atomicAdd(&(bar)[XB_TMO], 1u); break; } } } } while (0)
+
+struct XcdBarrier {
+    unsigned* bar; unsigned x;
+    volatile LAS unsigned* st;
+};
+
+__device__ __forceinline__ XcdBarrier xcd_barrier_post(unsigned* bar, volatile LAS unsigned* st) {
+    XcdBarrier b; b.bar = bar; b.x = xb_xcc_id(); b.st = st;
+    if (threadIdx.x == 0) (void)xb_add(&bar[XB_XCNT(b.x)], 1u);
+    return b;
+}
+__device__ __forceinline__ void xcd_barrier_complete(unsigned* bar, unsigned x, unsigned& nloc, unsigned& nx) {
+    const unsigned G = gridDim.x * gridDim.y * gridDim.z;
+    unsigned sum, cnt, mine, sp = 0u;
+    for (;;) {
+        sum = 0u; cnt = 0u; mine = 0u;
+#pragma unroll
+        for (unsigned j = 0; j < 16; ++j) { const unsigned c = xb_ld(&bar[XB_XCNT(j)]); sum += c; cnt += (c > 0u) ? 1u : 0u; mine = (j == x) ? c : mine; }
+        if (sum == G) break;
+        __builtin_amdgcn_s_sleep(1);
+        if ((++sp & 255u) == 0u) { if (xb_ld(&bar[XB_TMO])) break; if (sp > XB_SPIN_CAP) { atomicAdd(&bar[XB_TMO], 1u); break; } }
+    }
+    nloc = mine > 0u ? mine : 1u; nx = cnt > 0u ? cnt : 1u;
+}
+
+__device__ __forceinline__ void xcd_barrier(const XcdBarrier& b) {
+    asm volatile("s_waitcnt vmcnt(0)" ::: "memory");
+    __syncthreads();
+    if (threadIdx.x == 0) {
+        unsigned* bar = b.bar;
+        __builtin_amdgcn_s_waitcnt(0);
+        unsigned nloc = b.st[0], nx = b.st[1];
+        if (nloc == 0u) { xcd_barrier_complete(bar, b.x, nloc, nx); b.st[0] = nloc; b.st[1] = nx; }
+        const unsigned old = xb_add(&bar[XB_XSUB(b.x)], 1u);
+        const unsigned gen = old / nloc;
+        if (old + 1u == (gen + 1u) * nloc) {
+            __builtin_amdgcn_fence(__ATOMIC_RELEASE, "agent");
+            asm volatile("s_waitcnt vmcnt(0)" ::: "memory");
+            const unsigned og = xb_add(&bar[XB_TOP], 1u);
+            const unsigned tg = og / nx;
+            if (og + 1u == (tg + 1u) * nx) xb_add(&bar[XB_TOPGEN], 1u);
+            else XB_SPIN(xb_ld(&bar[XB_TOPGEN]) == tg, bar);
+            __builtin_amdgcn_fence(__ATOMIC_ACQUIRE, "agent");
+            xb_add(&bar[XB_XGEN(b.x)], 1u);
+            asm volatile("s_waitcnt vmcnt(0)" ::: "memory");
+        } else {
+            XB_SPIN(xb_ld(&bar[XB_XGEN(b.x)]) == gen, bar);
+            __builtin_amdgcn_fence(__ATOMIC_ACQUIRE, "agent");
+            asm volatile("s_waitcnt vmcnt(0)" ::: "memory");
+        }
+    }
+    __syncthreads();
+}
+
 struct Args { const float* in[18]; float* out; unsigned char* ws; };
 constexpr int PTAB_OFF = 131072 + 4096;
 __device__ __forceinline__ const float* ldptr(LAS unsigned char* lds, int i) {
@@ -591,10 +666,10 @@
         f32x4 v[4]; float s = 0.f;
 #pragma unroll
         for (int j = 0; j < 4; ++j) { v[j] = yr[64 * j]; s += (v[j][0] + v[j][1]) + (v[j][2] + v[j][3]); }
-        const float mean = wave_sum(s) * (1.f / DM); float s2 = 0.f;
+        const float mean = wave_sum(s, lane) * (1.f / DM); float s2 = 0.f;
 #pragma unroll
         for (int j = 0; j < 4; ++j) { v[j] = v[j] - mean; s2 += (v[j][0] * v[j][0] + v[j][1] * v[j][1]) + (v[j][2] * v[j][2] + v[j][3] * v[j][3]); }
-        const float rstd = 1.f / sqrtf(wave_sum(s2) * (1.f / DM) + 1e-5f);
+        const float rstd = 1.f / sqrtf(wave_sum(s2, lane) * (1.f / DM) + 1e-5f);
         unsigned long long* o8 = (unsigned long long*)(XB + (size_t)m * DM) + lane;
 #pragma unroll
         for (int j = 0; j < 4; ++j) { const f32x4 gv = ((const f32x4*)g)[lane + 64 * j], bv = ((const f32x4*)bt)[lane + 64 * j];
@@ -610,6 +685,10 @@
     const int tid0 = threadIdx.x;
     const int G = gridDim.x, bid0 = blockIdx.x;
     const int NGW = G * 8;
+    unsigned* const barw = (unsigned*)a.ws + 1024;
+    if (bid0 == 0) for (int i = tid0; i < XCD_BAR_WORDS; i += 512) __hip_atomic_store(barw + i, 0u, __ATOMIC_RELAXED, __HIP_MEMORY_SCOPE_AGENT);
+    volatile LAS unsigned* const bst = (volatile LAS unsigned*)(lds + PTAB_OFF + 256);
+    if (tid0 < 2) bst[tid0] = 0u;
     if (tid0 == 0) { LAS unsigned long long* pt = (LAS unsigned long long*)(lds + PTAB_OFF);
 #pragma unroll
         for (int i = 0; i < 18; ++i) pt[i] = (unsigned long long)a.in[i]; }
@@ -621,6 +700,7 @@
           const f32x4 u = *(const f32x4*)(xs + i * 8), v = *(const f32x4*)(xs + i * 8 + 4);
           v4u o; o.x = pk2(u[0], u[1]); o.y = pk2(u[2], u[3]); o.z = pk2(v[0], v[1]); o.w = pk2(v[2], v[3]); *(v4u*)(XB + i * 8) = o; } }
     grid.sync();
+    const XcdBarrier xbar = xcd_barrier_post(barw, bst);
 #ifdef PROBE_ATT2
     int rep = 0;
 #endif
@@ -668,6 +748,9 @@
             const bf16* QK = (const bf16*)(ws + WS_QK); const bf16* VT = (const bf16*)(ws + WS_VT);
             const float lam_init = 0.8f - 0.6f * expf(-0.3f * (float)layer);
 #ifndef NO_A
+#ifdef PROBE_A2
+            for (int rep = 0; rep < 2; ++rep)
+#endif
             for (int u = bid; u < 256; u += G)
                 att::attnA_unit(lds, QK, VT, (bf16*)(ws + WS_ODA), MC, u >> 6, (u >> 4) & 3, u & 15, ldptr(lds, 3) + layer * 256, ldptr(lds, 4) + layer * 128, ldptr(lds, 17), lam_init, tid, wave, lane);
 #endif
@@ -687,9 +770,9 @@
 #ifdef PROBE_ATT2
         if (kind == 2) { if (rep == 0) { rep = 1; --step; sync = false; } else rep = 0; }
 #endif
-        if (sync && step + 1 < NLAYER * 18) { grid.sync();
+        if (sync && step + 1 < NLAYER * 18) { xcd_barrier(xbar);
 #ifdef PROBE_SYNC2
-            grid.sync();
+            xcd_barrier(xbar);
 #endif
         }
     }
```

New measurement: 12.37 ms. -6.7%, faster.
